# Performance work log

Hardware: AMD Instinct MI355X
Metric: run time of the kernel (lower is better)

## Reference

```python
"""Hybrid bidirectional encoder trunk (DEPTH layers), applied with shared weights to two request groups.

Per layer (pre-RMSNorm everywhere, plain residual adds):
  h = x + 1/2 * SwiGLU_1(rms(x))                       (macaron half-step FFN)
  u = rms(h) @ W_in                                    (one combined input projection, columns partitioned)
  mix = concat[ MLA(u_mla) , HGRN2_bidir(u_hgrn) ]     (parallel head groups, 512 + 512 = 1024 wide)
  h = h + mix @ W_o                                    (one output projection)
  h = h + 1/2 * SwiGLU_2(rms(h))                       (macaron half-step FFN)
  h = h + sigmoid(rms(h) @ W_pg) * (p[l] @ W_pp)       (per-layer input embedding)
final RMSNorm.

Inputs:  x_prompt (BATCH, SEQ, D_MODEL), x_sample (DEC_BATCH, DEC_SEQ, D_MODEL),
         p_prompt (DEPTH, BATCH, SEQ, 256), p_sample (DEPTH, DEC_BATCH, DEC_SEQ, 256), weights.
Outputs: (y_prompt (BATCH, SEQ, D_MODEL), y_sample (DEC_BATCH, DEC_SEQ, D_MODEL)).
"""
import math
import jax, jax.numpy as jnp
from jax import lax

D_MODEL = 1024
BATCH = 2
SEQ = 16384
DEPTH = 1
DEC_BATCH = 16
DEC_SEQ = 4096

PLE_DIM = 256
D_FF = 2816
EPS = 1e-6
MLA_HEADS = 8
QK_NOPE = 64
QK_ROPE = 32
V_HEAD = 64
Q_LORA = 384
KV_LORA = 256
MLA_WIDTH = MLA_HEADS * V_HEAD
ROPE_BASE = 10000.0
Q_BLOCK = 128
HG_HEADS = 4
HG_DK = 128
HG_DV = 128
HG_KDIM = HG_HEADS * HG_DK
HG_WIDTH = HG_HEADS * HG_DV
CHUNK = 64
D_MIX = MLA_WIDTH + HG_WIDTH
IN_SIZES = (Q_LORA, KV_LORA, QK_ROPE, HG_KDIM, HG_WIDTH, HG_KDIM, HG_KDIM, HG_WIDTH)
D_IN = Q_LORA + KV_LORA + QK_ROPE + 3 * HG_KDIM + 2 * HG_WIDTH


def _rms(x, g):
    xf = x.astype(jnp.float32)
    y = xf * lax.rsqrt(jnp.mean(xf * xf, axis=-1, keepdims=True) + EPS)
    return y.astype(x.dtype) * g


def _swiglu(x, wg, wu, wd):
    return (jax.nn.silu(x @ wg) * (x @ wu)) @ wd


def _rope(x, cos, sin):
    x1, x2 = jnp.split(x, 2, axis=-1)
    return jnp.concatenate([x1 * cos - x2 * sin, x1 * sin + x2 * cos], axis=-1)


def _split_cols(u):
    out = []
    start = 0
    for n in IN_SIZES:
        out.append(u[..., start:start + n])
        start += n
    return out


def _mla(c_q, c_kv, k_r, q_norm, kv_norm, w_uq, w_uk, w_uv):
    """Bidirectional multi-head latent attention. c_q (B,S,Q_LORA), c_kv (B,S,KV_LORA), k_r (B,S,QK_ROPE)."""
    B, S, _ = c_q.shape
    q = (_rms(c_q, q_norm) @ w_uq).reshape(B, S, MLA_HEADS, QK_NOPE + QK_ROPE)
    q_nope, q_rope = q[..., :QK_NOPE], q[..., QK_NOPE:]
    ckv = _rms(c_kv, kv_norm)
    k_nope = (ckv @ w_uk).reshape(B, S, MLA_HEADS, QK_NOPE)
    v = (ckv @ w_uv).reshape(B, S, MLA_HEADS, V_HEAD)
    inv_freq = jnp.exp(jnp.arange(0, QK_ROPE, 2, dtype=jnp.float32) * (-math.log(ROPE_BASE) / QK_ROPE))
    ang = jnp.arange(S, dtype=jnp.float32)[:, None] * inv_freq[None, :]
    cos = jnp.cos(ang).astype(c_q.dtype)
    sin = jnp.sin(ang).astype(c_q.dtype)
    q_rope = _rope(q_rope, cos[:, None, :], sin[:, None, :])
    k_r = _rope(k_r, cos, sin)
    nb = S // Q_BLOCK
    qn = q_nope.reshape(B, nb, Q_BLOCK, MLA_HEADS, QK_NOPE).transpose(1, 0, 2, 3, 4)
    qr = q_rope.reshape(B, nb, Q_BLOCK, MLA_HEADS, QK_ROPE).transpose(1, 0, 2, 3, 4)
    scale = (QK_NOPE + QK_ROPE) ** -0.5

    def block(args):
        qn_b, qr_b = args
        s = (jnp.einsum('bqhd,bkhd->bhqk', qn_b, k_nope)
             + jnp.einsum('bqhr,bkr->bhqk', qr_b, k_r))
        pr = jax.nn.softmax(s.astype(jnp.float32) * scale, axis=-1).astype(v.dtype)
        return jnp.einsum('bhqk,bkhd->bqhd', pr, v)

    o = lax.map(block, (qn, qr))
    return o.transpose(1, 0, 2, 3, 4).reshape(B, S, MLA_WIDTH)


def _hgrn_chunk_scan(q, k, v, logf):
    """S_t = diag(f_t) S_{t-1} + k_t v_t^T, o_t = S_t^T q_t, chunkwise. q,k,logf (B,H,S,DK); v (B,H,S,DV)."""
    B, H, S, dk = q.shape
    dv = v.shape[-1]
    n = S // CHUNK

    def chunks(t):
        return t.reshape(B, H, n, CHUNK, t.shape[-1]).transpose(2, 0, 1, 3, 4)

    lower = jnp.tril(jnp.ones((CHUNK, CHUNK), dtype=bool))[:, :, None]

    def step(state, inp):
        qc, kc, vc, gc = inp
        b = jnp.cumsum(gc, axis=2)
        o_inter = jnp.einsum('bhtk,bhkv->bhtv', qc * jnp.exp(b), state)
        diff = b[:, :, :, None, :] - b[:, :, None, :, :]
        dec = jnp.exp(jnp.where(lower, diff, -jnp.inf))
        a = jnp.einsum('bhtsk,bhsk->bhts', qc[:, :, :, None, :] * dec, kc)
        o = o_inter + jnp.einsum('bhts,bhsv->bhtv', a, vc)
        b_last = b[:, :, -1:, :]
        state = (jnp.exp(b_last[:, :, 0, :])[..., None] * state
                 + jnp.einsum('bhsk,bhsv->bhkv', kc * jnp.exp(b_last - b), vc))
        return state, o

    state0 = jnp.zeros((B, H, dk, dv), jnp.float32)
    _, o = lax.scan(step, state0, (chunks(q), chunks(k), chunks(v), chunks(logf)))
    return o.transpose(1, 2, 0, 3, 4).reshape(B, H, S, dv)


def _hgrn(h_q, h_i, h_ff, h_fb, h_g, lb_f, lb_b, o_norm):
    """Bidirectional HGRN2 head group; returns (B,S,HG_WIDTH)."""
    B, S, _ = h_q.shape

    def heads(t):
        return t.astype(jnp.float32).reshape(B, S, HG_HEADS, -1).transpose(0, 2, 1, 3)

    q = heads(jax.nn.silu(h_q))
    v = heads(h_i)

    def decay(h_f, lb):
        z = h_f.astype(jnp.float32)
        lb = lb.astype(jnp.float32)
        f = lb + (1.0 - lb) * jax.nn.sigmoid(z)
        return heads((1.0 - lb) * jax.nn.sigmoid(-z)), heads(jnp.log(f))

    k_f, g_f = decay(h_ff, lb_f)
    k_b, g_b = decay(h_fb, lb_b)
    o_fwd = _hgrn_chunk_scan(q, k_f, v, g_f)
    o_bwd = jnp.flip(_hgrn_chunk_scan(jnp.flip(q, axis=2), jnp.flip(k_b, axis=2),
                                      jnp.flip(v, axis=2), jnp.flip(g_b, axis=2)), axis=2)
    o = o_fwd + o_bwd
    o = (o * lax.rsqrt(jnp.mean(o * o, axis=-1, keepdims=True) + EPS)
         * o_norm.astype(jnp.float32).reshape(HG_HEADS, 1, HG_DV))
    o = o.transpose(0, 2, 1, 3).reshape(B, S, HG_WIDTH).astype(h_q.dtype)
    return o * jax.nn.silu(h_g)


def _trunk(x, p, ffn1_norm, ffn1_wg, ffn1_wu, ffn1_wd, mix_norm, w_in, q_norm, w_uq,
           kv_norm, w_uk, w_uv, hg_lb, hg_norm, w_o, ffn2_norm, ffn2_wg, ffn2_wu, ffn2_wd,
           ple_norm, w_ple_gate, w_ple_proj, final_norm):
    lb = jnp.cumsum(jax.nn.softmax(hg_lb.astype(jnp.float32), axis=1), axis=1)
    h = x
    for l in range(DEPTH):
        h = h + 0.5 * _swiglu(_rms(h, ffn1_norm[l]), ffn1_wg[l], ffn1_wu[l], ffn1_wd[l])
        u = _rms(h, mix_norm[l]) @ w_in[l]
        c_q, c_kv, k_r, h_q, h_i, h_ff, h_fb, h_g = _split_cols(u)
        mix = jnp.concatenate([
            _mla(c_q, c_kv, k_r, q_norm[l], kv_norm[l], w_uq[l], w_uk[l], w_uv[l]),
            _hgrn(h_q, h_i, h_ff, h_fb, h_g, lb[0, l], lb[1, l], hg_norm[l]),
        ], axis=-1)
        h = h + mix @ w_o[l]
        h = h + 0.5 * _swiglu(_rms(h, ffn2_norm[l]), ffn2_wg[l], ffn2_wu[l], ffn2_wd[l])
        gate = jax.nn.sigmoid(_rms(h, ple_norm[l]) @ w_ple_gate[l])
        h = h + gate * (p[l].astype(h.dtype) @ w_ple_proj[l])
    return _rms(h, final_norm)


def setup_inputs(seed: int = 0) -> dict:
    key = jax.random.key(seed)
    ks = jax.random.split(key, 32)
    f32 = jnp.float32

    def nrm(k, shape, fan_in):
        return jax.random.normal(k, shape, f32) * (fan_in ** -0.5)

    def gain(k, shape):
        return 1.0 + 0.05 * jax.random.normal(k, shape, f32)

    L = DEPTH
    return {
        "x_prompt": jax.random.normal(ks[0], (BATCH, SEQ, D_MODEL), f32),
        "x_sample": jax.random.normal(ks[1], (DEC_BATCH, DEC_SEQ, D_MODEL), f32),
        "p_prompt": jax.random.normal(ks[2], (DEPTH, BATCH, SEQ, PLE_DIM), f32),
        "p_sample": jax.random.normal(ks[3], (DEPTH, DEC_BATCH, DEC_SEQ, PLE_DIM), f32),
        "ffn1_norm": gain(ks[4], (L, D_MODEL)),
        "ffn1_wg": nrm(ks[5], (L, D_MODEL, D_FF), D_MODEL),
        "ffn1_wu": nrm(ks[6], (L, D_MODEL, D_FF), D_MODEL),
        "ffn1_wd": nrm(ks[7], (L, D_FF, D_MODEL), D_FF),
        "mix_norm": gain(ks[8], (L, D_MODEL)),
        "w_in": nrm(ks[9], (L, D_MODEL, D_IN), D_MODEL),
        "q_norm": gain(ks[10], (L, Q_LORA)),
        "w_uq": nrm(ks[11], (L, Q_LORA, MLA_HEADS * (QK_NOPE + QK_ROPE)), Q_LORA),
        "kv_norm": gain(ks[12], (L, KV_LORA)),
        "w_uk": nrm(ks[13], (L, KV_LORA, MLA_HEADS * QK_NOPE), KV_LORA),
        "w_uv": nrm(ks[14], (L, KV_LORA, MLA_HEADS * V_HEAD), KV_LORA),
        "hg_lb": 0.5 * jax.random.normal(ks[15], (2, L + 1, HG_KDIM), f32),
        "hg_norm": gain(ks[16], (L, HG_WIDTH)),
        "w_o": nrm(ks[17], (L, D_MIX, D_MODEL), D_MIX),
        "ffn2_norm": gain(ks[18], (L, D_MODEL)),
        "ffn2_wg": nrm(ks[19], (L, D_MODEL, D_FF), D_MODEL),
        "ffn2_wu": nrm(ks[20], (L, D_MODEL, D_FF), D_MODEL),
        "ffn2_wd": nrm(ks[21], (L, D_FF, D_MODEL), D_FF),
        "ple_norm": gain(ks[22], (L, D_MODEL)),
        "w_ple_gate": nrm(ks[23], (L, D_MODEL, D_MODEL), D_MODEL),
        "w_ple_proj": nrm(ks[24], (L, PLE_DIM, D_MODEL), PLE_DIM),
        "final_norm": gain(ks[25], (D_MODEL,)),
    }


def reference(x_prompt, x_sample, p_prompt, p_sample, ffn1_norm, ffn1_wg, ffn1_wu, ffn1_wd,
              mix_norm, w_in, q_norm, w_uq, kv_norm, w_uk, w_uv, hg_lb, hg_norm, w_o,
              ffn2_norm, ffn2_wg, ffn2_wu, ffn2_wd, ple_norm, w_ple_gate, w_ple_proj, final_norm):
    w = (ffn1_norm, ffn1_wg, ffn1_wu, ffn1_wd, mix_norm, w_in, q_norm, w_uq, kv_norm, w_uk, w_uv,
         hg_lb, hg_norm, w_o, ffn2_norm, ffn2_wg, ffn2_wu, ffn2_wd, ple_norm, w_ple_gate,
         w_ple_proj, final_norm)
    y_prompt = _trunk(x_prompt, p_prompt, *w)
    y_sample = _trunk(x_sample, p_sample, *w)
    return (y_prompt, y_sample)
```

## Files before the change

### kernel.hip

```cpp
#include <hip/hip_runtime.h>
#include <hip/hip_cooperative_groups.h>
#include <cstdio>
#include <cstdint>
namespace cg = cooperative_groups;

constexpr int DM = 1024, T_P = 32768, T_ALL = 98304, S_P = 16384, S_S = 4096;
constexpr int DFF = 2816, NGU = 5632, NIN = 3328, NMLA = 768, NHG = 2560, PLE = 256;
constexpr float EPS = 1e-6f;
__device__ __forceinline__ int row_pos(int row) { return row < T_P ? (row & (S_P - 1)) : (row & (S_S - 1)); }

namespace pg8 {
#define PG8_LAS __attribute__((address_space(3)))
typedef unsigned short bf16_t;
typedef short bf16x8 __attribute__((ext_vector_type(8)));
typedef float f32x4 __attribute__((ext_vector_type(4)));
typedef unsigned u32x4 __attribute__((ext_vector_type(4)));
constexpr int BM = 256, BK = 64, HALF = 128, HTB = HALF * BK * 2  , STAGE_BYTES = 8 * HTB, NXCD = 8, WGM = 8;

__host__ __device__ __forceinline__ int lds_byte(int r, int c) { const int st = (r >> 4) * 2 + (c >> 5), rr = r & 15, cc = c & 31, ob = rr * 64 + cc * 2; return st * 1024 + (ob ^ (((ob >> 9) & 1) << 5)); }
__host__ __device__ __forceinline__ void stage_rc(int b, int& R, int& C) { const int st = b / 1024, sb = b % 1024, swz = sb ^ (((sb >> 9) & 1) << 5); R = (st >> 1) * 16 + swz / 64; C = (st & 1) * 32 + (swz % 64) / 2; }
__host__ __device__ __forceinline__ int perm32(int rho) { const int n = rho >> 4, i = rho & 15; return 8 * (i >> 2) + 4 * n + (i & 3); }

struct Unit { int pm, pn; };
struct Gemm { const bf16_t* A; const bf16_t* Bt; int M, N, K, lda, ldb; };

struct StaticOrder {
    int nM, nN, nwg, G, c;
    __host__ __device__ void init(int M, int N, int G_, int c_) { nM = M / BM; nN = N / BM; nwg = nM * nN; G = G_; c = c_; }
    __host__ __device__ bool next(int i, Unit& u) const {
        const long L = (long)i * G + c; if (L >= nwg) return false;
        int wgid = (int)L; { const int q = nwg / NXCD, r = nwg % NXCD, xcd = wgid % NXCD, off = wgid / NXCD; wgid = (xcd < r ? xcd * (q + 1) : r * (q + 1) + (xcd - r) * q) + off; }
        const int nig = WGM * nN, gid = wgid / nig, fm = gid * WGM, gsz = (nM - fm) < WGM ? (nM - fm) : WGM;
        u.pm = fm + ((wgid % nig) % gsz); u.pn = (wgid % nig) / gsz; return true;
    }
    __device__ __forceinline__ void a_ready(const Unit&) const {}
    __device__ __forceinline__ void done(const Unit&) const {}
};
__device__ __forceinline__ unsigned cvt_pk_bf16(float lo, float hi) { unsigned r; asm volatile("v_cvt_pk_bf16_f32 %0, %1, %2" : "=v"(r) : "v"(lo), "v"(hi)); return r; }
typedef unsigned u32x2 __attribute__((ext_vector_type(2)));
__device__ __forceinline__ float bf2f(unsigned short h) { return __uint_as_float(((unsigned)h) << 16); }
__device__ __forceinline__ float fsigmoid(float x) { return __builtin_amdgcn_rcpf(1.0f + __expf(-x)); }
__device__ __forceinline__ float row_sum4(float s) { s += __shfl_xor(s, 16); s += __shfl_xor(s, 32); return s; }

struct EpiSwiGLU {
    static constexpr bool PERM = true, AFTER_DRAIN = false;
    bf16_t* O; const float* ss;
    __device__ __forceinline__ void operator()(const f32x4 (&acc)[2][2][4][2], const Unit& u, int wr, int wc, int fr, int fq) const {
        const int row0 = u.pm * BM + wr * 64 + fr; const int col0 = u.pn * HALF + wc * 32 + 8 * fq;
#pragma unroll
        for (int ai = 0; ai < 2; ++ai)
#pragma unroll
            for (int m = 0; m < 4; ++m) { const int row = row0 + ai * HALF + m * 16; const float r = rsqrtf(ss[row] * (1.0f / 1024.0f) + 1e-6f);
                float v[8];
#pragma unroll
                for (int n = 0; n < 2; ++n)
#pragma unroll
                    for (int j = 0; j < 4; ++j) { const float g = acc[ai][0][m][n][j] * r, uu = acc[ai][1][m][n][j] * r; v[n * 4 + j] = g * fsigmoid(g) * uu; }
                u32x4 w; w.x = cvt_pk_bf16(v[0], v[1]); w.y = cvt_pk_bf16(v[2], v[3]); w.z = cvt_pk_bf16(v[4], v[5]); w.w = cvt_pk_bf16(v[6], v[7]);
                *(u32x4*)(O + (size_t)row * 2816 + col0) = w; }
    }
};
template <int MODE> struct EpiRes {
    static constexpr bool PERM = false, AFTER_DRAIN = false;
    const float* xp; const float* xs; float* out; bf16_t* hb; float* ssout; const float* ssin; const bf16_t* proj;
    __device__ __forceinline__ void operator()(const f32x4 (&acc)[2][2][4][2], const Unit& u, int wr, int wc, int fr, int fq) const {
        const int row0 = u.pm * BM + wr * 64 + fr; const int col0 = u.pn * BM + wc * 32 + 4 * fq;
#pragma unroll
        for (int ai = 0; ai < 2; ++ai)
#pragma unroll
            for (int m = 0; m < 4; ++m) { const int row = row0 + ai * HALF + m * 16; float sq = 0.f; float r3 = 0.f;
                if (MODE == 3) r3 = rsqrtf(ssin[row] * (1.0f / 1024.0f) + 1e-6f);
#pragma unroll
                for (int bj = 0; bj < 2; ++bj)
#pragma unroll
                    for (int n = 0; n < 2; ++n) { const int col = col0 + bj * HALF + n * 16; const size_t off = (size_t)row * 1024 + col; f32x4 b, v;
                        if (MODE == 0) { b = (row < 32768) ? *(const f32x4*)(xp + off) : *(const f32x4*)(xs + (off - (size_t)32768 * 1024)); v = b + acc[ai][bj][m][n] * 0.5f; }
                        else if (MODE == 1) { const u32x2 hb2 = *(const u32x2*)(hb + off); b[0] = __uint_as_float(hb2.x << 16); b[1] = __uint_as_float(hb2.x & 0xffff0000u); b[2] = __uint_as_float(hb2.y << 16); b[3] = __uint_as_float(hb2.y & 0xffff0000u); v = b + acc[ai][bj][m][n]; }
                        else if (MODE == 2) { b = *(const f32x4*)(out + off); v = b + acc[ai][bj][m][n] * 0.5f; }
                        else { b = *(const f32x4*)(out + off); const u32x2 p2 = *(const u32x2*)(proj + off); f32x4 pr; pr[0] = __uint_as_float(p2.x << 16); pr[1] = __uint_as_float(p2.x & 0xffff0000u); pr[2] = __uint_as_float(p2.y << 16); pr[3] = __uint_as_float(p2.y & 0xffff0000u);
                            const f32x4 a = acc[ai][bj][m][n] * r3; f32x4 gt; gt[0] = fsigmoid(a[0]); gt[1] = fsigmoid(a[1]); gt[2] = fsigmoid(a[2]); gt[3] = fsigmoid(a[3]); v = b + gt * pr; }
                        sq += (v[0] * v[0] + v[1] * v[1]) + (v[2] * v[2] + v[3] * v[3]);
                        if (MODE != 0) *(f32x4*)(out + off) = v;
                        if (MODE != 3) { u32x2 w; w.x = cvt_pk_bf16(v[0], v[1]); w.y = cvt_pk_bf16(v[2], v[3]); *(u32x2*)(hb + off) = w; } }
                sq = row_sum4(sq);
                if (fq == 0) atomicAdd(ssout + row, sq); }
    }
};
struct EpiWin {
    static constexpr bool PERM = false, AFTER_DRAIN = false;
    bf16_t* umla; bf16_t* uhg; bf16_t* kr; const float* ss1; float* ssq; float* sskv; const float* ropec; const float* ropes;
    __device__ __forceinline__ void operator()(const f32x4 (&acc)[2][2][4][2], const Unit& u, int wr, int wc, int fr, int fq) const {
        const int row0 = u.pm * BM + wr * 64 + fr; const int pn = u.pn;
        bf16_t* dst; int ld, colt;
        if (pn < 3) { dst = umla; ld = 768; colt = pn * BM; } else { dst = uhg; ld = 2560; colt = (pn - 3) * BM; }
        const int col0 = colt + wc * 32 + 4 * fq;
#pragma unroll
        for (int ai = 0; ai < 2; ++ai)
#pragma unroll
            for (int m = 0; m < 4; ++m) { const int row = row0 + ai * HALF + m * 16; const float r = rsqrtf(ss1[row] * (1.0f / 1024.0f) + 1e-6f);
                float sq0 = 0.f, sq1 = 0.f; f32x4 v[2][2];
#pragma unroll
                for (int bj = 0; bj < 2; ++bj)
#pragma unroll
                    for (int n = 0; n < 2; ++n) { v[bj][n] = acc[ai][bj][m][n] * r; const f32x4 x = v[bj][n]; const float s = (x[0] * x[0] + x[1] * x[1]) + (x[2] * x[2] + x[3] * x[3]); if (bj == 0) sq0 += s; else sq1 += s;
                        u32x2 w; w.x = cvt_pk_bf16(x[0], x[1]); w.y = cvt_pk_bf16(x[2], x[3]); *(u32x2*)(dst + (size_t)row * ld + col0 + bj * HALF + n * 16) = w; }
                if (pn < 3) { float s = (pn == 1) ? sq0 : (sq0 + sq1); s = row_sum4(s); if (fq == 0) atomicAdd((pn == 2 ? sskv : ssq) + row, s); }
                if (pn == 1 && wc == 0) {
                    const int pos = row_pos(row); const f32x4 cs = *(const f32x4*)(ropec + pos * 16 + 4 * fq), sn = *(const f32x4*)(ropes + pos * 16 + 4 * fq);
                    const f32x4 x1 = v[1][0], x2 = v[1][1]; const f32x4 o1 = x1 * cs - x2 * sn, o2 = x1 * sn + x2 * cs;
                    u32x2 w1, w2; w1.x = cvt_pk_bf16(o1[0], o1[1]); w1.y = cvt_pk_bf16(o1[2], o1[3]); w2.x = cvt_pk_bf16(o2[0], o2[1]); w2.y = cvt_pk_bf16(o2[2], o2[3]);
                    *(u32x2*)(kr + (size_t)row * 32 + 4 * fq) = w1; *(u32x2*)(kr + (size_t)row * 32 + 16 + 4 * fq) = w2; } }
    }
};
struct EpiBf {
    static constexpr bool PERM = true, AFTER_DRAIN = false;
    bf16_t* O0; bf16_t* O1; int ld; int split; const float* ss; float inv_n;
    __device__ __forceinline__ void operator()(const f32x4 (&acc)[2][2][4][2], const Unit& u, int wr, int wc, int fr, int fq) const {
        const int row0 = u.pm * BM + wr * 64 + fr; bf16_t* base = O0; int colt = u.pn * BM; if (u.pn >= split) { base = O1; colt = (u.pn - split) * BM; }
        const int col0 = colt + wc * 32 + 8 * fq;
#pragma unroll
        for (int ai = 0; ai < 2; ++ai)
#pragma unroll
            for (int m = 0; m < 4; ++m) { const int row = row0 + ai * HALF + m * 16; const float r = ss ? rsqrtf(ss[row] * inv_n + 1e-6f) : 1.0f;
#pragma unroll
                for (int bj = 0; bj < 2; ++bj) { const f32x4 v0 = acc[ai][bj][m][0] * r, v1 = acc[ai][bj][m][1] * r;
                    u32x4 w; w.x = cvt_pk_bf16(v0[0], v0[1]); w.y = cvt_pk_bf16(v0[2], v0[3]); w.z = cvt_pk_bf16(v1[0], v1[1]); w.w = cvt_pk_bf16(v1[2], v1[3]);
                    *(u32x4*)(base + (size_t)row * ld + col0 + bj * HALF) = w; } }
    }
};
template <class Epi, class Sched, bool ALIGN_EPI = false, bool SP2 = false>
__device__ __forceinline__ void gemm_phase(PG8_LAS unsigned char* lds, const Gemm g, const Sched& S, const Epi& E) {
    int tid_ = threadIdx.x; asm volatile("" : "+v"(tid_)); const int tid = tid_, wid = __builtin_amdgcn_readfirstlane(tid >> 6), lane = tid & 63, wr = wid >> 2, wc = wid & 3, fr = lane & 15, fq = lane >> 4;
    const int K = g.K, nt = K / BK;
    unsigned voffA[2], voffB[2];
#pragma unroll
    for (int i = 0; i < 2; ++i) { int R, C; stage_rc(tid * 16 + i * 8192, R, C); const int Rb = Epi::PERM ? ((R & ~31) + perm32(R & 31)) : R;
        voffA[i] = (unsigned)(R * g.lda + C) * 2u; voffB[i] = (unsigned)(Rb * g.ldb + C) * 2u; }
    const size_t kstep = (size_t)(BK * 2);
    const size_t hstepA = (size_t)HALF * g.lda * 2, hstepB = (size_t)HALF * g.ldb * 2;
    const size_t tstepA = 2 * hstepA, tstepB = 2 * hstepB;
    const unsigned ldsw = (unsigned)wid * 1024u;
    const int aoff = lds_byte(wr * 64 + fr, fq * 8), boff = lds_byte(wc * 32 + fr, fq * 8);
#define PG8_SA(b, h) (((b) * 2 + (h)) * HTB)
#define PG8_SB(b, h) ((4 + (b) * 2 + (h)) * HTB)
#define PG8_STAGE(bufoff, gbase, voff) do { _Pragma("unroll") for (int _i = 0; _i < 2; ++_i) \
        __builtin_amdgcn_global_load_lds((const unsigned*)((const char*)(gbase) + (voff)[_i]), (PG8_LAS unsigned*)(lds + (bufoff) + ldsw + _i * 8192), 16, 0, 0); } while (0)
#define PG8_LDA(dst, b, h) do { _Pragma("unroll") for (int m = 0; m < 4; ++m) _Pragma("unroll") for (int k = 0; k < 2; ++k) dst[m][k] = *(const PG8_LAS bf16x8*)(lds + PG8_SA(b, h) + aoff + m * 2048 + k * 1024); } while (0)
#define PG8_LDB(dst, b, h) do { _Pragma("unroll") for (int n = 0; n < 2; ++n) _Pragma("unroll") for (int k = 0; k < 2; ++k) dst[n][k] = *(const PG8_LAS bf16x8*)(lds + PG8_SB(b, h) + boff + n * 2048 + k * 1024); } while (0)
#define PG8_MMA(ai, bj, At, Bt) do { __builtin_amdgcn_s_setprio(1); _Pragma("unroll") for (int m = 0; m < 4; ++m) _Pragma("unroll") for (int n = 0; n < 2; ++n) _Pragma("unroll") for (int k = 0; k < 2; ++k) \
        acc[ai][bj][m][n] = __builtin_amdgcn_mfma_f32_16x16x32_bf16(Bt[n][k], At[m][k], acc[ai][bj][m][n], 0, 0, 0); __builtin_amdgcn_s_setprio(0); } while (0)
#define PG8_WAIT_V(n) asm volatile("s_waitcnt vmcnt(" #n ")" ::: "memory")
#define PG8_WAIT_L(n) asm volatile("s_waitcnt lgkmcnt(" #n ")" ::: "memory")
#define PG8_BAR __builtin_amdgcn_s_barrier()
#define PG8_SCHED __builtin_amdgcn_sched_barrier(0)
    Unit cur, nxt; int ui = 0;
    if (!S.next(0, cur)) return;
    f32x4 acc[2][2][4][2];
#pragma unroll
    for (int a = 0; a < 2; ++a)
#pragma unroll
        for (int b = 0; b < 2; ++b)
#pragma unroll
            for (int m = 0; m < 4; ++m)
#pragma unroll
                for (int n = 0; n < 2; ++n) acc[a][b][m][n] = (f32x4){0.f, 0.f, 0.f, 0.f};
    bf16x8 At[4][2], B0[2][2], B1[2][2];
    const char* cA = (const char*)g.A + (size_t)cur.pm * tstepA; const char* cB = (const char*)g.Bt + (size_t)cur.pn * tstepB;
    S.a_ready(cur);
    if constexpr (SP2) {
        PG8_STAGE(PG8_SB(0, 0), cB, voffB); PG8_STAGE(PG8_SB(0, 1), cB + hstepB, voffB); PG8_STAGE(PG8_SA(0, 0), cA, voffA); PG8_STAGE(PG8_SA(0, 1), cA + hstepA, voffA);
        if (wr == 1) PG8_BAR;
        PG8_WAIT_V(2); PG8_BAR;
        PG8_STAGE(PG8_SB(1, 0), cB + kstep, voffB); PG8_STAGE(PG8_SA(1, 0), cA + kstep, voffA); PG8_STAGE(PG8_SB(1, 1), cB + hstepB + kstep, voffB);
        PG8_WAIT_V(6); PG8_BAR;
    } else {
        PG8_STAGE(PG8_SB(0, 0), cB, voffB); PG8_STAGE(PG8_SA(0, 0), cA, voffA); PG8_STAGE(PG8_SB(0, 1), cB + hstepB, voffB); PG8_STAGE(PG8_SA(0, 1), cA + hstepA, voffA);
        if (wr == 1) PG8_BAR;
        PG8_WAIT_V(4); PG8_BAR;
        PG8_STAGE(PG8_SB(1, 0), cB + kstep, voffB); PG8_STAGE(PG8_SA(1, 0), cA + kstep, voffA); PG8_STAGE(PG8_SB(1, 1), cB + hstepB + kstep, voffB);
        PG8_WAIT_V(6); PG8_BAR;
    }
    for (;;) {
        const bool has_next = S.next(ui + 1, nxt);
        const char* nA = has_next ? (const char*)g.A + (size_t)nxt.pm * tstepA : cA; const char* nB = has_next ? (const char*)g.Bt + (size_t)nxt.pn * tstepB : cB;
        for (int t = 0; t < nt; t += 2) {
            const bool last = (t == nt - 2);
            const char* a1 = cA + (size_t)(t + 1) * kstep;
            const char* a2 = last ? nA : cA + (size_t)(t + 2) * kstep; const char* b2 = last ? nB : cB + (size_t)(t + 2) * kstep;
            const char* a3 = a2 + kstep; const char* b3 = b2 + kstep;
            if (last && has_next) S.a_ready(nxt);
            if constexpr (SP2) {
            PG8_LDB(B0, 0, 0); PG8_LDB(B1, 0, 1); PG8_SCHED; PG8_LDA(At, 0, 0); PG8_STAGE(PG8_SA(1, 1), a1 + hstepA, voffA);
            PG8_WAIT_V(8); PG8_WAIT_L(0); PG8_BAR; PG8_MMA(0, 0, At, B0); PG8_MMA(0, 1, At, B1); PG8_BAR; PG8_SCHED;
            PG8_LDA(At, 0, 1); PG8_STAGE(PG8_SB(0, 0), b2, voffB); PG8_STAGE(PG8_SB(0, 1), b2 + hstepB, voffB); PG8_STAGE(PG8_SA(0, 0), a2, voffA);
            PG8_WAIT_V(8); PG8_WAIT_L(0); PG8_BAR; PG8_MMA(1, 0, At, B0); PG8_MMA(1, 1, At, B1); PG8_BAR; PG8_SCHED;
            PG8_LDB(B0, 1, 0); PG8_LDB(B1, 1, 1); PG8_SCHED; PG8_LDA(At, 1, 0); PG8_STAGE(PG8_SA(0, 1), a2 + hstepA, voffA);
            PG8_WAIT_V(8); PG8_WAIT_L(0); PG8_BAR; PG8_MMA(0, 0, At, B0); PG8_MMA(0, 1, At, B1); PG8_BAR; PG8_SCHED;
            PG8_LDA(At, 1, 1); PG8_STAGE(PG8_SB(1, 0), b3, voffB); PG8_STAGE(PG8_SB(1, 1), b3 + hstepB, voffB); PG8_STAGE(PG8_SA(1, 0), a3, voffA);
            PG8_WAIT_V(8); PG8_WAIT_L(0); PG8_BAR; PG8_MMA(1, 0, At, B0); PG8_MMA(1, 1, At, B1); PG8_BAR; PG8_SCHED;
            } else {
            PG8_LDB(B0, 0, 0); PG8_SCHED; PG8_LDA(At, 0, 0); PG8_STAGE(PG8_SA(1, 1), a1 + hstepA, voffA);
            PG8_WAIT_L(8); PG8_BAR; PG8_WAIT_L(0); PG8_MMA(0, 0, At, B0); PG8_BAR; PG8_SCHED;
            PG8_LDB(B1, 0, 1); PG8_STAGE(PG8_SB(0, 0), b2, voffB);
            PG8_BAR; PG8_WAIT_L(0); PG8_MMA(0, 1, At, B1); PG8_BAR;
            PG8_LDA(At, 0, 1); PG8_STAGE(PG8_SA(0, 0), a2, voffA);
            PG8_BAR; PG8_WAIT_L(0); PG8_MMA(1, 0, At, B0); PG8_BAR; PG8_SCHED;
            PG8_STAGE(PG8_SB(0, 1), b2 + hstepB, voffB);
            PG8_WAIT_V(6); PG8_BAR; PG8_MMA(1, 1, At, B1); PG8_BAR;
            PG8_LDB(B0, 1, 0); PG8_SCHED; PG8_LDA(At, 1, 0); PG8_STAGE(PG8_SA(0, 1), a2 + hstepA, voffA);
            PG8_WAIT_L(8); PG8_BAR; PG8_WAIT_L(0); PG8_MMA(0, 0, At, B0); PG8_BAR; PG8_SCHED;
            PG8_LDB(B1, 1, 1); PG8_STAGE(PG8_SB(1, 0), b3, voffB);
            PG8_BAR; PG8_WAIT_L(0); PG8_MMA(0, 1, At, B1); PG8_BAR;
            PG8_LDA(At, 1, 1); PG8_STAGE(PG8_SA(1, 0), a3, voffA);
            PG8_BAR; PG8_WAIT_L(0); PG8_MMA(1, 0, At, B0); PG8_BAR; PG8_SCHED;
            PG8_STAGE(PG8_SB(1, 1), b3 + hstepB, voffB);
            PG8_WAIT_V(6); PG8_BAR; PG8_MMA(1, 1, At, B1); PG8_BAR;
            }
        }
        if constexpr (ALIGN_EPI) { if (wr == 0) PG8_BAR; }
        if constexpr (!Epi::AFTER_DRAIN) { E(acc, cur, wr, wc, fr, fq); S.done(cur); }
        if (!has_next) break;
#pragma unroll
        for (int a = 0; a < 2; ++a)
#pragma unroll
            for (int b = 0; b < 2; ++b)
#pragma unroll
                for (int m = 0; m < 4; ++m)
#pragma unroll
                    for (int n = 0; n < 2; ++n) acc[a][b][m][n] = (f32x4){0.f, 0.f, 0.f, 0.f};
        cur = nxt; cA = nA; cB = nB; ++ui;
        if constexpr (ALIGN_EPI) { if (wr == 1) PG8_BAR; }
    }
    PG8_WAIT_V(0);
    if constexpr (!ALIGN_EPI) { if (wr == 0) PG8_BAR; }
    PG8_BAR;
    if constexpr (Epi::AFTER_DRAIN) { E.fused(acc, cur, wr, wc, fr, fq, lds, wid, lane); S.done(cur); }
#undef PG8_SA
#undef PG8_SB
#undef PG8_STAGE
#undef PG8_LDA
#undef PG8_LDB
#undef PG8_MMA
#undef PG8_WAIT_V
#undef PG8_WAIT_L
#undef PG8_BAR
#undef PG8_SCHED
}
}

namespace att {
typedef unsigned short bf16_t;
using bf16x8 = __attribute__((ext_vector_type(8))) short;
using s16x4  = __attribute__((ext_vector_type(4))) short;
using f32x16 = __attribute__((ext_vector_type(16))) float;
using u32x4  = __attribute__((ext_vector_type(4))) unsigned;
constexpr int NW = 8, QBLK = 32, KVBLK = 64;
constexpr float SCALE = 0.10206207261596575f;
constexpr float THR = 8.f;
constexpr int LDQ = 768, LDKN = 512, LDKR = 32, LDV = 512, LDO = 1024;
constexpr int SHM_V = 64 * 128 * 2, SHM_K = 64 * 128 * 2;
#define KSWZ(row, colB) ((row) * 256 + ((colB) ^ (((row) & 7) << 4)))
#define SBAR() __builtin_amdgcn_sched_barrier(0)
__device__ __forceinline__ int crow(int r, int hi) { return (r & 3) + 8 * (r >> 2) + 4 * hi; }
__device__ __forceinline__ unsigned cvtpk(float lo, float hi) { unsigned r; asm volatile("v_cvt_pk_bf16_f32 %0, %1, %2" : "=v"(r) : "v"(lo), "v"(hi)); return r; }
__device__ __forceinline__ void partialSM(f32x16& p0, f32x16& p1, float& m_reg, float& mn, float& alpha) {
  constexpr float C = SCALE * 1.4426950408889634f;
  float pmax = p0[0];
#pragma unroll
  for (int r = 1; r < 16; ++r) pmax = fmaxf(pmax, p0[r]);
#pragma unroll
  for (int r = 0; r < 16; ++r) pmax = fmaxf(pmax, p1[r]);
  { auto rr = __builtin_amdgcn_permlane32_swap(__float_as_uint(pmax), __float_as_uint(pmax), false, false);
    pmax = fmaxf(__uint_as_float(rr[0]), __uint_as_float(rr[1])); }
  if (__builtin_expect(__all(pmax - m_reg <= THR / SCALE), 1)) { mn = m_reg; alpha = 1.f; }
  else { mn = fmaxf(m_reg, pmax); alpha = __builtin_amdgcn_exp2f((m_reg - mn) * C); m_reg = mn; }
  float mnC = -mn * C;
#pragma unroll
  for (int r = 0; r < 16; ++r) p0[r] = fmaf(p0[r], C, mnC);
#pragma unroll
  for (int r = 0; r < 16; ++r) p1[r] = fmaf(p1[r], C, mnC);
#pragma unroll
  for (int r = 0; r < 16; ++r) p0[r] = __builtin_amdgcn_exp2f(p0[r]);
}
__device__ __forceinline__ void finishSM(f32x16& p0, f32x16& p1, float alpha, float& l_reg, bf16x8& pa0, bf16x8& pa1, bf16x8& pa2, bf16x8& pa3) {
#pragma unroll
  for (int r = 0; r < 16; ++r) p1[r] = __builtin_amdgcn_exp2f(p1[r]);
  float ps = 0;
#pragma unroll
  for (int r = 0; r < 16; ++r) ps += p0[r];
#pragma unroll
  for (int r = 0; r < 16; ++r) ps += p1[r];
  { auto rr = __builtin_amdgcn_permlane32_swap(__float_as_uint(ps), __float_as_uint(ps), false, false);
    ps = __uint_as_float(rr[0]) + __uint_as_float(rr[1]); }
  l_reg = l_reg * alpha + ps;
#define PK4(P, BASE, OUT) do { unsigned a0 = cvtpk(P[BASE + 0], P[BASE + 1]), a1 = cvtpk(P[BASE + 2], P[BASE + 3]);   \
    unsigned b0 = cvtpk(P[BASE + 4], P[BASE + 5]), b1 = cvtpk(P[BASE + 6], P[BASE + 7]);                              \
    auto r0 = __builtin_amdgcn_permlane32_swap(a0, b0, false, false); auto r1 = __builtin_amdgcn_permlane32_swap(a1, b1, false, false); \
    u32x4 w = {r0[0], r1[0], r0[1], r1[1]}; OUT = *reinterpret_cast<bf16x8*>(&w); } while (0)
  PK4(p0, 0, pa0); PK4(p0, 8, pa1); PK4(p1, 0, pa2); PK4(p1, 8, pa3);
#undef PK4
}
__device__ __forceinline__ void qkt(f32x16& p0, f32x16& p1, const bf16_t* Ks, const bf16x8* qr, int r32, int hi) {
  p0 = f32x16{}; p1 = f32x16{};
#pragma unroll
  for (int d0 = 0; d0 < 6; ++d0) { int cb = (d0 * 16 + hi * 8) * 2;
    bf16x8 b0 = *reinterpret_cast<const bf16x8*>((const char*)Ks + KSWZ(r32, cb));
    bf16x8 b1 = *reinterpret_cast<const bf16x8*>((const char*)Ks + KSWZ(32 + r32, cb));
    p0 = __builtin_amdgcn_mfma_f32_32x32x16_bf16(b0, qr[d0], p0, 0, 0, 0);
    p1 = __builtin_amdgcn_mfma_f32_32x32x16_bf16(b1, qr[d0], p1, 0, 0, 0); }
}
__device__ __forceinline__ int v_st(int k, int c) { const int kk = (k & ~0xC) | ((k & 4) << 1) | ((k & 8) >> 1); return ((kk >> 3) * 4 + (c >> 5)) * 512 + ((kk & 7) * 32 + (c & 31)) * 2; }
__device__ __forceinline__ int v_rd_base(int lane) { return ((lane & 3) << 3) | (((lane >> 2) & 3) << 6) | (((lane >> 4) & 1) << 5) | (((lane >> 5) & 1) << 8); }
constexpr int v_rd_off(int d0, int ks, int half) { return d0 * 512 + ks * 4096 + half * 2048; }
template <int OFF> __device__ __forceinline__ s16x4 tr_read(int vb) {
  s16x4 r; asm volatile("ds_read_b64_tr_b16 %0, %1 offset:%2" : "=&v"(r) : "v"(vb), "i"(OFF) : "memory"); return r;
}
template <int D0> __device__ __forceinline__ void pv_one(f32x16& od, int vb, bf16x8 pa0, bf16x8 pa1, bf16x8 pa2, bf16x8 pa3) {
  const s16x4 l0 = tr_read<v_rd_off(D0, 0, 0)>(vb), h0 = tr_read<v_rd_off(D0, 0, 1)>(vb), l1 = tr_read<v_rd_off(D0, 1, 0)>(vb), h1 = tr_read<v_rd_off(D0, 1, 1)>(vb);
  const s16x4 l2 = tr_read<v_rd_off(D0, 2, 0)>(vb), h2 = tr_read<v_rd_off(D0, 2, 1)>(vb), l3 = tr_read<v_rd_off(D0, 3, 0)>(vb), h3 = tr_read<v_rd_off(D0, 3, 1)>(vb);
  asm volatile("s_waitcnt lgkmcnt(0)" ::: "memory"); SBAR();
#define PK(L, H) (bf16x8){L[0], L[1], L[2], L[3], H[0], H[1], H[2], H[3]}
  od = __builtin_amdgcn_mfma_f32_32x32x16_bf16(pa0, PK(l0, h0), od, 0, 0, 0);
  od = __builtin_amdgcn_mfma_f32_32x32x16_bf16(pa1, PK(l1, h1), od, 0, 0, 0);
  od = __builtin_amdgcn_mfma_f32_32x32x16_bf16(pa2, PK(l2, h2), od, 0, 0, 0);
  od = __builtin_amdgcn_mfma_f32_32x32x16_bf16(pa3, PK(l3, h3), od, 0, 0, 0);
#undef PK
}
__device__ __forceinline__ void pv_d0(f32x16* o, int vb, bf16x8 pa0, bf16x8 pa1, bf16x8 pa2, bf16x8 pa3) {
  pv_one<0>(o[0], vb, pa0, pa1, pa2, pa3); pv_one<1>(o[1], vb, pa0, pa1, pa2, pa3);
}
__device__ __forceinline__ void attn_unit(const bf16_t* __restrict__ Qb, const bf16_t* __restrict__ KNh, const bf16_t* __restrict__ KRb, const bf16_t* __restrict__ Vh,
                                          bf16_t* __restrict__ Ob, int seq, int qrow0, const float* __restrict__ ropec, const float* __restrict__ ropes, char* lds) {
  int tid_ = threadIdx.x; asm volatile("" : "+v"(tid_)); const int tid = tid_, wid = __builtin_amdgcn_readfirstlane(tid >> 6), lane = tid & 63, r32 = lane & 31, hi = lane >> 5;
  bf16_t* V_lds = (bf16_t*)lds; bf16_t* K_lds = (bf16_t*)(lds + 2 * SHM_V);
  float* ws = (float*)(lds + 2 * SHM_V + 2 * SHM_K) + wid * 64; float* li_l = ws; float* al_l = ws + 32;
  float m_reg = -1e30f, l_reg = 0; f32x16 o[2] = {}; bf16x8 qr[6];
  const bf16_t* Qw = Qb + (long)(wid * QBLK + r32) * LDQ + hi * 8;
#pragma unroll
  for (int d0 = 0; d0 < 6; ++d0) qr[d0] = *reinterpret_cast<const bf16x8*>(Qw + d0 * 16);
  {
    const int pos = row_pos(qrow0 + wid * QBLK + r32); const float* cp = ropec + pos * 16 + 8 * hi; const float* sp = ropes + pos * 16 + 8 * hi;
    unsigned w1[4], w2[4];
#pragma unroll
    for (int e = 0; e < 8; e += 2) { float o1[2], o2[2];
#pragma unroll
      for (int f = 0; f < 2; ++f) { const float x1 = __uint_as_float(((unsigned)(unsigned short)qr[4][e + f]) << 16), x2 = __uint_as_float(((unsigned)(unsigned short)qr[5][e + f]) << 16); const float c = cp[e + f], s = sp[e + f];
        o1[f] = x1 * c - x2 * s; o2[f] = x1 * s + x2 * c; }
      w1[e >> 1] = cvtpk(o1[0], o1[1]); w2[e >> 1] = cvtpk(o2[0], o2[1]); }
    u32x4 v1 = {w1[0], w1[1], w1[2], w1[3]}, v2 = {w2[0], w2[1], w2[2], w2[3]}; qr[4] = *reinterpret_cast<bf16x8*>(&v1); qr[5] = *reinterpret_cast<bf16x8*>(&v2); }
  const int sr = tid >> 4, sc = (tid & 15) * 8, vst0 = v_st(sr, sc), vst1 = v_st(32 + sr, sc);
  const bf16_t* kp = (sc < 64) ? (KNh + sc) : (KRb + ((sc - 64) & 31)); const int kld = (sc < 64) ? LDKN : LDKR;
  const bf16_t* vp = Vh + (sc & 63);
  const int vb0 = (int)(uintptr_t)V_lds + v_rd_base(lane);
  struct { bf16x8 vs0, vs1, ks0, ks1; } sr_[2];
#define SLOAD(i, k0) do { sr_[i].vs0 = *reinterpret_cast<const bf16x8*>(&vp[(long)((k0) + sr) * LDV]); sr_[i].vs1 = *reinterpret_cast<const bf16x8*>(&vp[(long)((k0) + 32 + sr) * LDV]); \
    sr_[i].ks0 = *reinterpret_cast<const bf16x8*>(&kp[(long)((k0) + sr) * kld]); sr_[i].ks1 = *reinterpret_cast<const bf16x8*>(&kp[(long)((k0) + 32 + sr) * kld]); } while (0)
#define SWRITE(b, i) do { *(bf16x8*)((char*)V_lds + (b) * SHM_V + vst0) = sr_[i].vs0;          \
    *(bf16x8*)((char*)V_lds + (b) * SHM_V + vst1) = sr_[i].vs1; int kc = sc * 2;               \
    *(bf16x8*)((char*)K_lds + (b) * SHM_K + KSWZ(sr, kc)) = sr_[i].ks0;                       \
    *(bf16x8*)((char*)K_lds + (b) * SHM_K + KSWZ(32 + sr, kc)) = sr_[i].ks1; } while (0)
#define SWAIT() asm volatile("s_waitcnt vmcnt(4)" ::: "memory")
#define RESC(a) do { if (__any((a) < 1.f)) { if (hi == 0) al_l[r32] = (a); asm volatile("s_waitcnt lgkmcnt(0)" ::: "memory"); \
    _Pragma("unroll") for (int d = 0; d < 2; ++d) _Pragma("unroll") for (int r = 0; r < 16; ++r) o[d][r] *= al_l[crow(r, hi)]; } } while (0)
  f32x16 pA0, pA1, pB0, pB1; float mnA, mnB, alA, alB; bf16x8 pa0, pa1, pa2, pa3; const int NT = seq / KVBLK;
  constexpr int SE = 0, SO = 1;
  SLOAD(SE, 0); asm volatile("s_waitcnt vmcnt(0)" ::: "memory"); SWRITE(0, SE); __syncthreads();
  qkt(pA0, pA1, K_lds, qr, r32, hi); partialSM(pA0, pA1, m_reg, mnA, alA);
  SLOAD(SO, KVBLK); if (2 < NT) SLOAD(SE, 2 * KVBLK);
  SWAIT(); SWRITE(1, SO); __syncthreads();
  for (int j = 1; j + 1 < NT; j += 2) {
    SBAR(); qkt(pB0, pB1, (bf16_t*)((char*)K_lds + SHM_K), qr, r32, hi);
    finishSM(pA0, pA1, alA, l_reg, pa0, pa1, pa2, pa3); SBAR();
    SLOAD(SO, (j + 2) * KVBLK); SBAR();
    pv_d0(o, vb0, pa0, pa1, pa2, pa3); partialSM(pB0, pB1, m_reg, mnB, alB);
    __syncthreads(); SWAIT(); SWRITE(0, SE);
    RESC(alB); __syncthreads();
    SBAR(); qkt(pA0, pA1, K_lds, qr, r32, hi);
    finishSM(pB0, pB1, alB, l_reg, pa0, pa1, pa2, pa3); SBAR();
    if (j + 3 < NT) SLOAD(SE, (j + 3) * KVBLK); SBAR();
    pv_d0(o, vb0 + (int)SHM_V, pa0, pa1, pa2, pa3); partialSM(pA0, pA1, m_reg, mnA, alA);
    __syncthreads(); SWAIT(); SWRITE(1, SO);
    RESC(alA); __syncthreads();
  }
  SBAR(); qkt(pB0, pB1, (bf16_t*)((char*)K_lds + SHM_K), qr, r32, hi);
  finishSM(pA0, pA1, alA, l_reg, pa0, pa1, pa2, pa3); SBAR();
  pv_d0(o, vb0, pa0, pa1, pa2, pa3); partialSM(pB0, pB1, m_reg, mnB, alB);
  __syncthreads(); RESC(alB);
  finishSM(pB0, pB1, alB, l_reg, pa0, pa1, pa2, pa3); SBAR();
  pv_d0(o, vb0 + (int)SHM_V, pa0, pa1, pa2, pa3);
  if (hi == 0) li_l[r32] = l_reg; asm volatile("s_waitcnt lgkmcnt(0)" ::: "memory");
  float rli[16];
#pragma unroll
  for (int r = 0; r < 16; ++r) rli[r] = __builtin_amdgcn_rcpf(li_l[crow(r, hi)]);
  bf16_t* Ow = Ob + (long)(wid * QBLK) * LDO;
#pragma unroll
  for (int r = 0; r < 16; ++r) { int orow = crow(r, hi);
#pragma unroll
    for (int d0 = 0; d0 < 2; ++d0) { const unsigned w = cvtpk(o[d0][r] * rli[r], 0.f); Ow[(long)orow * LDO + d0 * 32 + r32] = (bf16_t)(w & 0xffffu); } }
  __syncthreads();
#undef SLOAD
#undef SWRITE
#undef SWAIT
#undef RESC
}
#undef KSWZ
#undef SBAR
}
namespace hg {
typedef unsigned short bf16_t;
using bf16x8 = __attribute__((ext_vector_type(8))) short;
using f32x16 = __attribute__((ext_vector_type(16))) float;
using f32x4  = __attribute__((ext_vector_type(4))) float;
using u32x4  = __attribute__((ext_vector_type(4))) unsigned;
#define SWZ256(row, colB) ((row) * 256 + ((colB) ^ (((row) & 7) << 4)))
#define SWZ128(row, colB) ((row) * 128 + ((colB) ^ (((row) & 7) << 4)))
constexpr int L_ST = 0, L_QH = 32768, L_KH = 49152, L_KT = 65536, L_VT = 81920, L_GB = 98304, L_SEG = 131072, L_DD = 133120, L_LB = 133632;
__device__ __forceinline__ int crow(int r, int hi) { return (r & 3) + 8 * (r >> 2) + 4 * hi; }
__device__ __forceinline__ unsigned cvtpk(float lo, float hi) { unsigned r; asm volatile("v_cvt_pk_bf16_f32 %0, %1, %2" : "=v"(r) : "v"(lo), "v"(hi)); return r; }
__device__ __forceinline__ float bf2f(unsigned short h) { return __uint_as_float(((unsigned)h) << 16); }
template <int MODE> __device__ __forceinline__ void chain(const bf16_t* __restrict__ U, float* __restrict__ OP, const float* __restrict__ hg_lb, int rowbase, int S, int h, int dir, int tau0, int nchunk,
                                                   const float* __restrict__ slot_in, float* __restrict__ slot_out, float* __restrict__ dseg_out, char* lds) {
  int tid_ = threadIdx.x; asm volatile("" : "+v"(tid_)); const int tid = tid_, wid = __builtin_amdgcn_readfirstlane(tid >> 6), lane = tid & 63, r32 = lane & 31, hi = lane >> 5;
  float* GB = (float*)(lds + L_GB); float* SEG = (float*)(lds + L_SEG); float* DD = (float*)(lds + L_DD); float* LB = (float*)(lds + L_LB);
  char* ST = lds + L_ST; char* QH = lds + L_QH; char* KH = lds + L_KH; char* KT = lds + L_KT; char* VT = lds + L_VT; char* AL = lds + L_GB;
  if (tid < 128) { const float a0 = hg_lb[dir * 1024 + h * 128 + tid], a1 = hg_lb[dir * 1024 + 512 + h * 128 + tid]; LB[tid] = 1.0f / (1.0f + __expf(a1 - a0)); }
  f32x16 sacc[2]; sacc[0] = f32x16{}; sacc[1] = f32x16{};
  if (MODE == 3) {
    if (slot_in) {
#pragma unroll
      for (int i = 0; i < 2; ++i)
#pragma unroll
        for (int r = 0; r < 16; ++r) sacc[i][r] = slot_in[(32 * (wid & 3) + crow(r, hi)) * 128 + 32 * (2 * (wid >> 2) + i) + r32];
    }
#pragma unroll
    for (int i = 0; i < 2; ++i)
#pragma unroll
      for (int r = 0; r < 16; ++r) *(bf16_t*)(ST + SWZ256(32 * (wid & 3) + crow(r, hi), 2 * (32 * (2 * (wid >> 2) + i) + r32))) = (bf16_t)(cvtpk(sacc[i][r], 0.f) & 0xffffu);
  }
  float dseg = 1.0f;
  const int tau = tid >> 3, c0 = (tid & 7) * 16, segt = tau >> 4;
  const bf16_t* Ub = U + (size_t)rowbase * 2560 + h * 128 + c0;
  const size_t offq = 0, offv = 512, offf = (size_t)(2 + dir) * 512;
  float* OPd = OP + (size_t)dir * T_ALL * 512;
  bf16x8 nq0, nq1, nv0, nv1, nf0, nf1;
  { const int t1 = tau0 + tau; const int tok = dir ? (S - 1 - t1) : t1; const bf16_t* p = Ub + (size_t)tok * 2560;
    nq0 = *(const bf16x8*)(p + offq); nq1 = *(const bf16x8*)(p + offq + 8); nv0 = *(const bf16x8*)(p + offv); nv1 = *(const bf16x8*)(p + offv + 8); nf0 = *(const bf16x8*)(p + offf); nf1 = *(const bf16x8*)(p + offf + 8); }
  __syncthreads();
  for (int ci = 0; ci < nchunk; ++ci) {
    const bf16x8 qv[2] = {nq0, nq1}, vv[2] = {nv0, nv1}, fv[2] = {nf0, nf1};
    { const int cn = (ci + 1 < nchunk) ? ci + 1 : ci; const int t2 = tau0 + cn * 64 + tau; const int tok = dir ? (S - 1 - t2) : t2; const bf16_t* p = Ub + (size_t)tok * 2560;
      nq0 = *(const bf16x8*)(p + offq); nq1 = *(const bf16x8*)(p + offq + 8); nv0 = *(const bf16x8*)(p + offv); nv1 = *(const bf16x8*)(p + offv + 8); nf0 = *(const bf16x8*)(p + offf); nf1 = *(const bf16x8*)(p + offf + 8); }
    float qq[16], kk[16];
#pragma unroll
    for (int j = 0; j < 16; ++j) {
      const float z = bf2f((unsigned short)fv[j >> 3][j & 7]); const float x = bf2f((unsigned short)qv[j >> 3][j & 7]);
      const float lbv = LB[c0 + j]; const float sg = __builtin_amdgcn_rcpf(1.0f + __expf(-z)); const float f = lbv + (1.0f - lbv) * sg;
      kk[j] = 1.0f - f; qq[j] = x * __builtin_amdgcn_rcpf(1.0f + __expf(-x));
      GB[tau * 128 + c0 + j] = __logf(f);
    }
    __syncthreads();
    { const int k = tid & 127, seg = tid >> 7; float run = 0.f;
#pragma unroll
      for (int j = 0; j < 16; ++j) { run += GB[(16 * seg + j) * 128 + k]; GB[(16 * seg + j) * 128 + k] = run; }
      SEG[seg * 128 + k] = run; }
    __syncthreads();
    { unsigned qh[8], kh[8];
#pragma unroll
      for (int j = 0; j < 16; j += 2) {
        float g2[2], gl2[2];
#pragma unroll
        for (int e = 0; e < 2; ++e) { const int col = c0 + j + e; const float s0 = SEG[col], s1 = SEG[128 + col], s2 = SEG[256 + col];
          const float off = (segt >= 1 ? s0 : 0.f) + (segt >= 2 ? s1 : 0.f) + (segt >= 3 ? s2 : 0.f);
          g2[e] = GB[tau * 128 + col] + off; gl2[e] = GB[63 * 128 + col] + ((s0 + s1) + s2); }
        const float ea = __expf(g2[0]), eb = __expf(g2[1]);
        qh[j >> 1] = cvtpk(qq[j] * ea, qq[j + 1] * eb);
        kh[j >> 1] = cvtpk(kk[j] * __expf(fminf(-g2[0], 80.f)), kk[j + 1] * __expf(fminf(-g2[1], 80.f)));
        const unsigned kt = cvtpk(kk[j] * __expf(gl2[0] - g2[0]), kk[j + 1] * __expf(gl2[1] - g2[1]));
        *(bf16_t*)(KT + SWZ128(c0 + j, 2 * tau)) = (bf16_t)(kt & 0xffffu); *(bf16_t*)(KT + SWZ128(c0 + j + 1, 2 * tau)) = (bf16_t)(kt >> 16);
        *(bf16_t*)(VT + SWZ128(c0 + j, 2 * tau)) = (bf16_t)vv[j >> 3][j & 7]; *(bf16_t*)(VT + SWZ128(c0 + j + 1, 2 * tau)) = (bf16_t)vv[(j + 1) >> 3][(j + 1) & 7];
        if (tau == 63) { DD[c0 + j] = __expf(gl2[0]); DD[c0 + j + 1] = __expf(gl2[1]); }
      }
      *(u32x4*)(QH + SWZ256(tau, 2 * c0)) = (u32x4){qh[0], qh[1], qh[2], qh[3]}; *(u32x4*)(QH + SWZ256(tau, 2 * c0 + 16)) = (u32x4){qh[4], qh[5], qh[6], qh[7]};
      *(u32x4*)(KH + SWZ256(tau, 2 * c0)) = (u32x4){kh[0], kh[1], kh[2], kh[3]}; *(u32x4*)(KH + SWZ256(tau, 2 * c0 + 16)) = (u32x4){kh[4], kh[5], kh[6], kh[7]};
    }
    __syncthreads();
    if (MODE == 3 && wid < 4 && wid != 1) { const int ti = wid >> 1, si = wid & 1; f32x16 a = f32x16{};
#pragma unroll
      for (int k8 = 0; k8 < 8; ++k8) { const int cb = (16 * k8 + 8 * hi) * 2;
        const bf16x8 av = *(const bf16x8*)(QH + SWZ256(32 * ti + r32, cb)); const bf16x8 bv = *(const bf16x8*)(KH + SWZ256(32 * si + r32, cb));
        a = __builtin_amdgcn_mfma_f32_32x32x16_bf16(av, bv, a, 0, 0, 0); }
#pragma unroll
      for (int r = 0; r < 16; ++r) { const int tl = 32 * ti + crow(r, hi), sl = 32 * si + r32; const float val = (sl <= tl) ? a[r] : 0.f;
        *(bf16_t*)(AL + SWZ128(tl, 2 * sl)) = (bf16_t)(cvtpk(val, 0.f) & 0xffffu); } }
    if (MODE == 3) __syncthreads();
    { const int th = wid >> 2, vb = wid & 3;
      if (MODE == 3) { f32x16 o = f32x16{};
      const int nks = th ? 4 : 2;
      for (int ks = 0; ks < nks; ++ks) { const int cb = (16 * ks + 8 * hi) * 2;
        const bf16x8 av = *(const bf16x8*)(AL + SWZ128(32 * th + r32, cb)); const bf16x8 bv = *(const bf16x8*)(VT + SWZ128(32 * vb + r32, cb));
        o = __builtin_amdgcn_mfma_f32_32x32x16_bf16(av, bv, o, 0, 0, 0); }
#pragma unroll
      for (int k8 = 0; k8 < 8; ++k8) { const int cb = (16 * k8 + 8 * hi) * 2;
        const bf16x8 av = *(const bf16x8*)(QH + SWZ256(32 * th + r32, cb)); const bf16x8 bv = *(const bf16x8*)(ST + SWZ256(32 * vb + r32, cb));
        o = __builtin_amdgcn_mfma_f32_32x32x16_bf16(av, bv, o, 0, 0, 0); }
#pragma unroll
      for (int r = 0; r < 16; ++r) { const int t2 = tau0 + ci * 64 + 32 * th + crow(r, hi); const int tok = dir ? (S - 1 - t2) : t2;
        OPd[(size_t)(rowbase + tok) * 512 + h * 128 + 32 * vb + r32] = o[r]; }
      } else { if (tid < 128) dseg *= DD[tid]; }
#pragma unroll
      for (int i = 0; i < 2; ++i) { const int kb = 2 * th + i; const float dk = DD[32 * kb + r32];
#pragma unroll
        for (int r = 0; r < 16; ++r) sacc[i][r] *= dk;
#pragma unroll
        for (int ks = 0; ks < 4; ++ks) { const int cb = (16 * ks + 8 * hi) * 2;
          const bf16x8 av = *(const bf16x8*)(VT + SWZ128(32 * vb + r32, cb)); const bf16x8 bv = *(const bf16x8*)(KT + SWZ128(32 * kb + r32, cb));
          sacc[i] = __builtin_amdgcn_mfma_f32_32x32x16_bf16(av, bv, sacc[i], 0, 0, 0); } }
    }
    __syncthreads();
    if (MODE == 3) { const int th = wid >> 2, vb = wid & 3;
#pragma unroll
      for (int i = 0; i < 2; ++i) { const int kb = 2 * th + i;
#pragma unroll
        for (int r = 0; r < 16; ++r) *(bf16_t*)(ST + SWZ256(32 * vb + crow(r, hi), 2 * (32 * kb + r32))) = (bf16_t)(cvtpk(sacc[i][r], 0.f) & 0xffffu); } }
  }
  if (MODE == 1) {
#pragma unroll
    for (int i = 0; i < 2; ++i)
#pragma unroll
      for (int r = 0; r < 16; ++r) slot_out[(32 * (wid & 3) + crow(r, hi)) * 128 + 32 * (2 * (wid >> 2) + i) + r32] = sacc[i][r];
    if (tid < 128) dseg_out[tid] = dseg;
  }
  __syncthreads();
}
#undef SWZ256
#undef SWZ128
}
typedef unsigned short bf16_t;
typedef float f32x4 __attribute__((ext_vector_type(4)));
typedef unsigned u32x4 __attribute__((ext_vector_type(4)));
typedef unsigned u32x2 __attribute__((ext_vector_type(2)));
typedef short bf16x8 __attribute__((ext_vector_type(8)));
#define LAS __attribute__((address_space(3)))
constexpr size_t MiB = 1u << 20;
constexpr size_t WS_SS = 0;
constexpr size_t WS_ROPEC = 4 * MiB, WS_ROPES = 5 * MiB;
constexpr size_t WS_W1GU = 16 * MiB, WS_W1D = 27 * MiB, WS_WIN = 33 * MiB, WS_WUQ = 40 * MiB, WS_WUKV = 41 * MiB, WS_WO = 42 * MiB, WS_W2GU = 44 * MiB, WS_W2D = 55 * MiB, WS_WPG = 61 * MiB, WS_WPP = 63 * MiB;
constexpr size_t WS_HB = 64 * MiB;
constexpr size_t WS_BIG = 256 * MiB;
constexpr size_t WS_UHG = WS_BIG, WS_UMLA = WS_BIG + 480 * MiB, WS_MIX = WS_BIG + 480 * MiB, WS_ACT = WS_BIG, WS_PROJ = WS_BIG;
constexpr size_t WS_PB = 928 * MiB;
constexpr size_t WS_SLOT = 976 * MiB;
constexpr size_t WS_DSEG = 8 * MiB;
constexpr size_t WS_END = 1024 * MiB;
constexpr size_t DO_Q = 0, DO_KN = 144 * MiB, DO_V = 240 * MiB, DO_KR = 336 * MiB;
constexpr int LDS_BYTES = 147456;

struct Params {
  const float* in[26];
  float* out; unsigned char* ws;
};

__device__ __forceinline__ unsigned f2bf(float f) { unsigned u = __builtin_bit_cast(unsigned, f); return (u + 0x7fffu + ((u >> 16) & 1u)) >> 16; }
__device__ __forceinline__ unsigned pk2(float lo, float hi) { return f2bf(lo) | (f2bf(hi) << 16); }
__device__ __forceinline__ float wave_sum(float v) {
#pragma unroll
  for (int o = 1; o < 64; o <<= 1) v += __shfl_xor(v, o);
  return v;
}
__device__ __forceinline__ void prep_item(const float* W, int ld, int col0, const float* fold, bf16_t* WT, int K, int n0, int k0, float* scr, int lane) {
#pragma unroll 8
  for (int i = 0; i < 32; ++i) { const int kk = 2 * i + (lane >> 5); float v = 0.f; if (W) { v = W[(size_t)(k0 + kk) * ld + col0 + (lane & 31)]; if (fold) v *= fold[k0 + kk]; } scr[kk * 33 + (lane & 31)] = v; }
  asm volatile("s_waitcnt lgkmcnt(0)" ::: "memory");
  const int c = lane & 7;
#pragma unroll
  for (int j = 0; j < 4; ++j) { const int n = (lane >> 3) + 8 * j; const float* s = scr + (8 * c) * 33 + n;
    u32x4 o; o.x = pk2(s[0 * 33], s[1 * 33]); o.y = pk2(s[2 * 33], s[3 * 33]); o.z = pk2(s[4 * 33], s[5 * 33]); o.w = pk2(s[6 * 33], s[7 * 33]);
    *(u32x4*)(WT + (size_t)(n0 + n) * K + k0 + 8 * c) = o; }
  asm volatile("s_waitcnt lgkmcnt(0)" ::: "memory");
}
__device__ __forceinline__ void sincos_d(double x, float& s, float& c) {
  const double TWO_PI = 6.283185307179586476925286766559, INV_2PI = 0.15915494309189533576888376337251;
  double k = __builtin_rint(x * INV_2PI); double r = x - k * TWO_PI;
  const double HALF_PI = 1.5707963267948966192313216916398;
  double q = __builtin_rint(r * 0.63661977236758134308); double y = r - q * HALF_PI; int qi = ((int)q) & 3;
  double y2 = y * y;
  double sp = y * (1.0 + y2 * (-1.0 / 6 + y2 * (1.0 / 120 + y2 * (-1.0 / 5040 + y2 * (1.0 / 362880 + y2 * (-1.0 / 39916800 + y2 * (1.0 / 6227020800.0)))))));
  double cp = 1.0 + y2 * (-0.5 + y2 * (1.0 / 24 + y2 * (-1.0 / 720 + y2 * (1.0 / 40320 + y2 * (-1.0 / 3628800 + y2 * (1.0 / 479001600.0 + y2 * (-1.0 / 87178291200.0)))))));
  double ss, cc;
  if (qi == 0) { ss = sp; cc = cp; } else if (qi == 1) { ss = cp; cc = -sp; } else if (qi == 2) { ss = -sp; cc = -cp; } else { ss = -cp; cc = sp; }
  s = (float)ss; c = (float)cc;
}

__device__ __forceinline__ void p0_prologue(const Params& P, unsigned char* ws, char* lds) {
  int tid_ = threadIdx.x; asm volatile("" : "+v"(tid_)); const int tid = tid_, lane = tid & 63, wave = tid >> 6;
  const int gw = blockIdx.x * 8 + wave, NGW = gridDim.x * 8;
  float* scr = (float*)(lds + wave * 16384);
  constexpr int NJ = 10;
  const int jN[NJ] = {NGU, 1024, NIN, 768, 1024, 1024, NGU, 1024, 1024, 1024};
  const int jK[NJ] = {1024, DFF, 1024, 384, 256, 1024, 1024, DFF, 1024, 256};
  int total = 0;
#pragma unroll
  for (int j = 0; j < NJ; ++j) total += (jN[j] / 32) * (jK[j] / 64);
  for (int it = gw; it < total; it += NGW) {
    int r = it, job = 0;
#pragma unroll
    for (int j = 0; j < NJ; ++j) { const int cnt = (jN[j] / 32) * (jK[j] / 64); if (job == j && r >= cnt) { r -= cnt; job = j + 1; } }
    int N = 0, K = 0;
#pragma unroll
    for (int j = 0; j < NJ; ++j) if (job == j) { N = jN[j]; K = jK[j]; }
    const int nblk = N / 32, kb = r / nblk, nb = r % nblk, k0 = 64 * kb, n0 = 32 * nb;
    const float* W = nullptr; int ld = 0, col0 = 0; const float* fold = nullptr; bf16_t* WT = nullptr;
    if (job == 0 || job == 6) { const int t = n0 >> 8, half = (n0 >> 7) & 1, j0 = n0 & 127; const int b = (job == 0) ? 5 : 19;
      W = P.in[b + half]; ld = DFF; col0 = 128 * t + j0; fold = P.in[(job == 0) ? 4 : 18]; WT = (bf16_t*)(ws + ((job == 0) ? WS_W1GU : WS_W2GU)); }
    else if (job == 1 || job == 7) { W = P.in[(job == 1) ? 7 : 21]; ld = 1024; col0 = n0; WT = (bf16_t*)(ws + ((job == 1) ? WS_W1D : WS_W2D)); }
    else if (job == 2) { ld = 3232; fold = P.in[8]; WT = (bf16_t*)(ws + WS_WIN); W = P.in[9];
      if (n0 < 384) col0 = n0; else if (n0 < 416) col0 = 640 + (n0 - 384); else if (n0 < 512) W = nullptr; else if (n0 < 768) col0 = 384 + (n0 - 512); else col0 = 672 + (n0 - 768); }
    else if (job == 3) { W = P.in[11]; ld = 768; col0 = n0; fold = P.in[10]; WT = (bf16_t*)(ws + WS_WUQ); }
    else if (job == 4) { if (n0 < 512) { W = P.in[13]; col0 = n0; } else { W = P.in[14]; col0 = n0 - 512; } ld = 512; fold = P.in[12]; WT = (bf16_t*)(ws + WS_WUKV); }
    else if (job == 5) { W = P.in[17]; ld = 1024; col0 = n0; WT = (bf16_t*)(ws + WS_WO); }
    else if (job == 8) { W = P.in[23]; ld = 1024; col0 = n0; fold = P.in[22]; WT = (bf16_t*)(ws + WS_WPG); }
    else { W = P.in[24]; ld = 1024; col0 = n0; WT = (bf16_t*)(ws + WS_WPP); }
    prep_item(W, ld, col0, fold, WT, K, n0, k0, scr, lane);
  }
  float* ss = (float*)(ws + WS_SS); bf16_t* HB = (bf16_t*)(ws + WS_HB); bf16_t* PB = (bf16_t*)(ws + WS_PB);
  for (int m = gw; m < T_ALL; m += NGW) {
    const float* xr = (m < T_P) ? P.in[0] + (size_t)m * DM : P.in[1] + (size_t)(m - T_P) * DM;
    const f32x4* x4 = (const f32x4*)xr + lane; float s = 0.f; f32x4 v[4];
#pragma unroll
    for (int j = 0; j < 4; ++j) { v[j] = x4[64 * j]; s += (v[j][0] * v[j][0] + v[j][1] * v[j][1]) + (v[j][2] * v[j][2] + v[j][3] * v[j][3]); }
    s = wave_sum(s);
    u32x2* o8 = (u32x2*)(HB + (size_t)m * DM) + lane;
#pragma unroll
    for (int j = 0; j < 4; ++j) { u32x2 w; w.x = pk2(v[j][0], v[j][1]); w.y = pk2(v[j][2], v[j][3]); o8[64 * j] = w; }
    const float* pr = (m < T_P) ? P.in[2] + (size_t)m * PLE : P.in[3] + (size_t)(m - T_P) * PLE;
    const f32x4 pv = ((const f32x4*)pr)[lane]; u32x2 w; w.x = pk2(pv[0], pv[1]); w.y = pk2(pv[2], pv[3]); ((u32x2*)(PB + (size_t)m * PLE))[lane] = w;
    if (lane < 7) ss[(size_t)lane * T_ALL + m] = (lane == 0) ? s : 0.f;
  }
  float* rc = (float*)(ws + WS_ROPEC); float* rs = (float*)(ws + WS_ROPES);
  for (int e = blockIdx.x * 512 + tid; e < S_P * 16; e += gridDim.x * 512) {
    const int pos = e >> 4, i = e & 15;
    const float cst = (float)(-9.210340371976184 / 32.0); const float arg = (float)(2 * i) * cst;
    const double a = (double)arg; const double nn = __builtin_rint(a * 1.4426950408889634); const double rr = a - nn * 0.69314718055994530942;
    double ex = 1.0 + rr * (1.0 + rr * (0.5 + rr * (1.0 / 6 + rr * (1.0 / 24 + rr * (1.0 / 120 + rr * (1.0 / 720 + rr * (1.0 / 5040 + rr * (1.0 / 40320 + rr * (1.0 / 362880 + rr * (1.0 / 3628800 + rr * (1.0 / 39916800)))))))))));
    ex = ex * __builtin_ldexp(1.0, (int)nn);
    const float invf = (float)ex; const float ang = (float)pos * invf;
    float sv, cv; sincos_d((double)ang, sv, cv); rc[e] = cv; rs[e] = sv;
  }
}
__device__ __forceinline__ void hg_combine(const float* OP, const bf16_t* U, const float* hg_norm, bf16_t* MIX) {
  int tid_ = threadIdx.x; asm volatile("" : "+v"(tid_)); const int lane = tid_ & 63, wave = tid_ >> 6; const int gw = blockIdx.x * 8 + wave, NGW = gridDim.x * 8;
  f32x4 gn0 = *(const f32x4*)(hg_norm + 8 * lane), gn1 = *(const f32x4*)(hg_norm + 8 * lane + 4);
  for (int m = gw; m < T_ALL; m += NGW) {
    const float* a = OP + (size_t)m * 512 + 8 * lane; const float* b = a + (size_t)T_ALL * 512;
    f32x4 o0 = *(const f32x4*)a + *(const f32x4*)b, o1 = *(const f32x4*)(a + 4) + *(const f32x4*)(b + 4);
    float s = (o0[0] * o0[0] + o0[1] * o0[1]) + (o0[2] * o0[2] + o0[3] * o0[3]) + (o1[0] * o1[0] + o1[1] * o1[1]) + (o1[2] * o1[2] + o1[3] * o1[3]);
    s += __shfl_xor(s, 1); s += __shfl_xor(s, 2); s += __shfl_xor(s, 4); s += __shfl_xor(s, 8);
    const float r = rsqrtf(s * (1.0f / 128.0f) + EPS);
    const bf16x8 g = *(const bf16x8*)(U + (size_t)m * 2560 + 2048 + 8 * lane);
    float ov[8] = {o0[0], o0[1], o0[2], o0[3], o1[0], o1[1], o1[2], o1[3]}; float gnv[8] = {gn0[0], gn0[1], gn0[2], gn0[3], gn1[0], gn1[1], gn1[2], gn1[3]};
    unsigned w[4];
#pragma unroll
    for (int j = 0; j < 8; j += 2) { float r2[2];
#pragma unroll
      for (int e = 0; e < 2; ++e) { const float x = __uint_as_float(((unsigned)(unsigned short)g[j + e]) << 16); const float sl = x * __builtin_amdgcn_rcpf(1.0f + __expf(-x)); r2[e] = ov[j + e] * r * gnv[j + e] * sl; }
      w[j >> 1] = pk2(r2[0], r2[1]); }
    *(u32x4*)(MIX + (size_t)m * 1024 + 512 + 8 * lane) = (u32x4){w[0], w[1], w[2], w[3]};
  }
}
__device__ __forceinline__ void final_norm(float* out, const float* ss4, const float* fn) {
  int tid_ = threadIdx.x; asm volatile("" : "+v"(tid_)); const int lane = tid_ & 63, wave = tid_ >> 6; const int gw = blockIdx.x * 8 + wave, NGW = gridDim.x * 8;
  f32x4 g[4];
#pragma unroll
  for (int j = 0; j < 4; ++j) g[j] = ((const f32x4*)fn)[lane + 64 * j];
  for (int m = gw; m < T_ALL; m += NGW) {
    const float r = rsqrtf(ss4[m] * (1.0f / 1024.0f) + EPS);
    f32x4* p = (f32x4*)(out + (size_t)m * DM) + lane;
#pragma unroll
    for (int j = 0; j < 4; ++j) { const f32x4 v = p[64 * j]; p[64 * j] = v * r * g[j]; }
  }
}

#define GSYNC() cg::this_grid().sync()

template <class Epi> __device__ __forceinline__ void run_gemm(LAS unsigned char* lds, const bf16_t* A, int lda, const bf16_t* Bt, int ldb, int N, int K, const Epi& E) {
  pg8::Gemm g{A, Bt, T_ALL, N, K, lda, ldb}; pg8::StaticOrder S; S.init(T_ALL, N, (int)gridDim.x, (int)blockIdx.x);
  pg8::gemm_phase<Epi, pg8::StaticOrder, true, true>(lds, g, S, E);
}

__global__ void __launch_bounds__(512, 2) mk_fwd(Params P) {
  extern __shared__ __attribute__((aligned(16))) unsigned char lds[];
  unsigned char* ws = P.ws; float* out = P.out; unsigned char* dob = (unsigned char*)P.out;
  LAS unsigned char* l3 = (LAS unsigned char*)lds;
  float* ss = (float*)(ws + WS_SS);
  float* ss0 = ss, *ss1 = ss + T_ALL, *ss2 = ss + 2 * (size_t)T_ALL, *ss3 = ss + 3 * (size_t)T_ALL, *ss4 = ss + 4 * (size_t)T_ALL, *ssq = ss + 5 * (size_t)T_ALL, *sskv = ss + 6 * (size_t)T_ALL;
  const float* ropec = (const float*)(ws + WS_ROPEC); const float* ropes = (const float*)(ws + WS_ROPES);
  bf16_t* HB = (bf16_t*)(ws + WS_HB); bf16_t* ACT = (bf16_t*)(ws + WS_ACT); bf16_t* UHG = (bf16_t*)(ws + WS_UHG); bf16_t* UMLA = (bf16_t*)(ws + WS_UMLA);
  bf16_t* MIX = (bf16_t*)(ws + WS_MIX); bf16_t* PROJ = (bf16_t*)(ws + WS_PROJ); bf16_t* PB = (bf16_t*)(ws + WS_PB);
  bf16_t* Qb = (bf16_t*)(dob + DO_Q); bf16_t* KN = (bf16_t*)(dob + DO_KN); bf16_t* Vb = (bf16_t*)(dob + DO_V); bf16_t* KR = (bf16_t*)(dob + DO_KR);

  p0_prologue(P, ws, (char*)lds);
  GSYNC();
  { pg8::EpiSwiGLU E{ACT, ss0}; run_gemm(l3, HB, 1024, (const bf16_t*)(ws + WS_W1GU), 1024, NGU, 1024, E); }
  GSYNC();
  { pg8::EpiRes<0> E{P.in[0], P.in[1], out, HB, ss1, nullptr, nullptr}; run_gemm(l3, ACT, DFF, (const bf16_t*)(ws + WS_W1D), DFF, 1024, DFF, E); }
  GSYNC();
  { pg8::EpiWin E{UMLA, UHG, KR, ss1, ssq, sskv, ropec, ropes}; run_gemm(l3, HB, 1024, (const bf16_t*)(ws + WS_WIN), 1024, NIN, 1024, E); }
  GSYNC();
  { pg8::EpiBf E{Qb, Qb, 768, 1000, ssq, 1.0f / 384.0f}; run_gemm(l3, UMLA, 768, (const bf16_t*)(ws + WS_WUQ), 384, 768, 384, E); }
  { pg8::EpiBf E{KN, Vb, 512, 2, sskv, 1.0f / 256.0f}; run_gemm(l3, UMLA + 512, 768, (const bf16_t*)(ws + WS_WUKV), 256, 1024, 256, E); }
  GSYNC();
  {
    const int G = gridDim.x, bx = blockIdx.x;
    if (G == 256) {
      const int xcd = bx & 7, idx = bx >> 3;
      for (int i = 0; i < 12; ++i) {
        int rowbase, seq, h, qb;
        if (i < 4) { const int pair = 2 * xcd + (i >> 1); const int b = pair >> 3; h = pair & 7; qb = idx * 2 + (i & 1); rowbase = b * S_P; seq = S_P; }
        else { const int j = i - 4; const int pair = 16 * xcd + 2 * j + (idx >> 4); const int b = pair >> 3; h = pair & 7; qb = idx & 15; rowbase = T_P + b * S_S; seq = S_S; }
        att::attn_unit(Qb + (size_t)(rowbase + qb * 256) * 768 + h * 96, KN + (size_t)rowbase * 512 + h * 64, KR + (size_t)rowbase * 32, Vb + (size_t)rowbase * 512 + h * 64,
                       MIX + (size_t)(rowbase + qb * 256) * 1024 + h * 64, seq, rowbase + qb * 256, ropec, ropes, (char*)lds);
      }
    } else {
      for (int u = bx; u < 3072; u += G) {
        int rowbase, seq, h, qb;
        if (u < 1024) { const int pair = u >> 6; const int b = pair >> 3; h = pair & 7; qb = u & 63; rowbase = b * S_P; seq = S_P; }
        else { const int v = u - 1024; const int pair = v >> 4; const int b = pair >> 3; h = pair & 7; qb = v & 15; rowbase = T_P + b * S_S; seq = S_S; }
        att::attn_unit(Qb + (size_t)(rowbase + qb * 256) * 768 + h * 96, KN + (size_t)rowbase * 512 + h * 64, KR + (size_t)rowbase * 32, Vb + (size_t)rowbase * 512 + h * 64,
                       MIX + (size_t)(rowbase + qb * 256) * 1024 + h * 64, seq, rowbase + qb * 256, ropec, ropes, (char*)lds);
      }
    }
  }
  GSYNC();
  {
    float* SLOT = (float*)(ws + WS_SLOT); float* DSEG = (float*)(ws + WS_DSEG);
    for (int u = blockIdx.x; u < 768; u += gridDim.x) {
      int chainid, seg, nseg;
      if (u < 256) { chainid = u >> 4; seg = u & 15; nseg = 16; } else { const int u2 = u - 256; chainid = 16 + (u2 >> 2); seg = u2 & 3; nseg = 4; }
      if (seg == nseg - 1) continue;
      int rowbase, S, h, dir;
      if (chainid < 16) { const int b = chainid >> 3; h = (chainid >> 1) & 3; dir = chainid & 1; rowbase = b * S_P; S = S_P; }
      else { const int c2 = chainid - 16; const int b = c2 >> 3; h = (c2 >> 1) & 3; dir = c2 & 1; rowbase = T_P + b * S_S; S = S_S; }
      hg::chain<1>(UHG, out, P.in[15], rowbase, S, h, dir, seg * 1024, 16, nullptr, SLOT + (size_t)u * 16384, DSEG + (size_t)u * 128, (char*)lds);
    }
  }
  GSYNC();
  {
    float* SLOT = (float*)(ws + WS_SLOT); const float* DSEG = (const float*)(ws + WS_DSEG);
    int tid_ = threadIdx.x; asm volatile("" : "+v"(tid_));
    for (int e = blockIdx.x * 512 + tid_; e < 144 * 16384; e += gridDim.x * 512) {
      const int chainid = e >> 14, el = e & 16383, k = el & 127;
      int u0, nseg; if (chainid < 16) { u0 = chainid * 16; nseg = 16; } else { u0 = 256 + (chainid - 16) * 4; nseg = 4; }
      float Sv = 0.f;
      for (int s = 1; s < nseg; ++s) { float* sl = SLOT + (size_t)(u0 + s - 1) * 16384 + el; Sv = DSEG[(size_t)(u0 + s - 1) * 128 + k] * Sv + *sl; *sl = Sv; }
    }
  }
  GSYNC();
  {
    const float* SLOT = (const float*)(ws + WS_SLOT);
    for (int u = blockIdx.x; u < 768; u += gridDim.x) {
      int chainid, seg;
      if (u < 256) { chainid = u >> 4; seg = u & 15; } else { const int u2 = u - 256; chainid = 16 + (u2 >> 2); seg = u2 & 3; }
      int rowbase, S, h, dir;
      if (chainid < 16) { const int b = chainid >> 3; h = (chainid >> 1) & 3; dir = chainid & 1; rowbase = b * S_P; S = S_P; }
      else { const int c2 = chainid - 16; const int b = c2 >> 3; h = (c2 >> 1) & 3; dir = c2 & 1; rowbase = T_P + b * S_S; S = S_S; }
      hg::chain<3>(UHG, out, P.in[15], rowbase, S, h, dir, seg * 1024, 16, seg ? SLOT + (size_t)(u - 1) * 16384 : nullptr, nullptr, nullptr, (char*)lds);
    }
  }
  GSYNC();
  hg_combine(out, UHG, P.in[16], MIX);
  GSYNC();
  { pg8::EpiRes<1> E{nullptr, nullptr, out, HB, ss2, nullptr, nullptr}; run_gemm(l3, MIX, 1024, (const bf16_t*)(ws + WS_WO), 1024, 1024, 1024, E); }
  GSYNC();
  { pg8::EpiSwiGLU E{ACT, ss2}; run_gemm(l3, HB, 1024, (const bf16_t*)(ws + WS_W2GU), 1024, NGU, 1024, E); }
  GSYNC();
  { pg8::EpiRes<2> E{nullptr, nullptr, out, HB, ss3, nullptr, nullptr}; run_gemm(l3, ACT, DFF, (const bf16_t*)(ws + WS_W2D), DFF, 1024, DFF, E); }
  GSYNC();
  { pg8::EpiBf E{PROJ, PROJ, 1024, 1000, nullptr, 0.f}; run_gemm(l3, PB, 256, (const bf16_t*)(ws + WS_WPP), 256, 1024, 256, E); }
  GSYNC();
  { pg8::EpiRes<3> E{nullptr, nullptr, out, HB, ss4, ss3, PROJ}; run_gemm(l3, HB, 1024, (const bf16_t*)(ws + WS_WPG), 1024, 1024, 1024, E); }
  GSYNC();
  final_norm(out, ss4, P.in[25]);
}

extern "C" void kernel_launch(void* const* d_in, const int* in_sizes, int n_in, void* d_out, int out_size, void* d_ws, size_t ws_size, hipStream_t stream) {
  static int grid = 0;
  if (grid == 0) {
    if (n_in != 26 || out_size != T_ALL * DM || ws_size < WS_END) { fprintf(stderr, "kernel_launch: unexpected shapes n_in %d out %d ws %zu\n", n_in, out_size, ws_size); grid = -1; return; }
    int dev = 0, cus = 0, per_cu = 0;
    if (hipGetDevice(&dev) != hipSuccess || hipDeviceGetAttribute(&cus, hipDeviceAttributeMultiprocessorCount, dev) != hipSuccess) { grid = -1; return; }
    if (hipFuncSetAttribute((const void*)mk_fwd, hipFuncAttributeMaxDynamicSharedMemorySize, LDS_BYTES) != hipSuccess) { fprintf(stderr, "kernel_launch: LDS attribute failed\n"); grid = -1; return; }
    if (hipOccupancyMaxActiveBlocksPerMultiprocessor(&per_cu, (const void*)mk_fwd, 512, LDS_BYTES) != hipSuccess || per_cu < 1) { fprintf(stderr, "kernel_launch: occupancy query says %d\n", per_cu); per_cu = 1; }
    (void)hipGetLastError();
    grid = cus;
  }
  if (grid < 0) return;
  Params p{};
  for (int i = 0; i < 26; ++i) p.in[i] = (const float*)d_in[i];
  p.out = (float*)d_out; p.ws = (unsigned char*)d_ws;
  void* args[] = {&p};
  hipError_t e = hipLaunchCooperativeKernel((void*)mk_fwd, dim3(grid), dim3(512), args, LDS_BYTES, stream);
  if (e != hipSuccess) fprintf(stderr, "cooperative launch failed: %s (grid %d)\n", hipGetErrorString(e), grid);
}
```

Baseline: 9.192 ms.

## Triple-buffer MLA attention K/V, fold softmax scale into Q, compute row sums via MFMA

The attention inner loop now uses three rotating LDS buffers for K/V, which removes one block barrier per half-iteration. The softmax scale and log2e are folded into the Q projection epilogue, and the running max is subtracted by seeding the QK^T MFMA accumulator with -m. This drops the per-element FMA before exp2. Row sums are accumulated with an extra MFMA against a ones vector instead of VALU reductions, and the K/V staging loads are restructured. The HGRN gate buffer also gets a padded stride and a new swizzle to reduce LDS bank conflicts. The cost is more LDS use and extra MFMA work, and the bf16 Q rounding now includes the scale.

```diff
diff --git a/kernel.hip b/kernel.hip
--- a/kernel.hip
+++ b/kernel.hip
@@ -114,14 +114,14 @@
 };
 struct EpiBf {
     static constexpr bool PERM = true, AFTER_DRAIN = false;
-    bf16_t* O0; bf16_t* O1; int ld; int split; const float* ss; float inv_n;
+    bf16_t* O0; bf16_t* O1; int ld; int split; const float* ss; float inv_n; float mul;
     __device__ __forceinline__ void operator()(const f32x4 (&acc)[2][2][4][2], const Unit& u, int wr, int wc, int fr, int fq) const {
         const int row0 = u.pm * BM + wr * 64 + fr; bf16_t* base = O0; int colt = u.pn * BM; if (u.pn >= split) { base = O1; colt = (u.pn - split) * BM; }
         const int col0 = colt + wc * 32 + 8 * fq;
 #pragma unroll
         for (int ai = 0; ai < 2; ++ai)
 #pragma unroll
-            for (int m = 0; m < 4; ++m) { const int row = row0 + ai * HALF + m * 16; const float r = ss ? rsqrtf(ss[row] * inv_n + 1e-6f) : 1.0f;
+            for (int m = 0; m < 4; ++m) { const int row = row0 + ai * HALF + m * 16; const float r = (ss ? rsqrtf(ss[row] * inv_n + 1e-6f) : 1.0f) * mul;
 #pragma unroll
                 for (int bj = 0; bj < 2; ++bj) { const f32x4 v0 = acc[ai][bj][m][0] * r, v1 = acc[ai][bj][m][1] * r;
                     u32x4 w; w.x = cvt_pk_bf16(v0[0], v0[1]); w.y = cvt_pk_bf16(v0[2], v0[3]); w.z = cvt_pk_bf16(v1[0], v1[1]); w.w = cvt_pk_bf16(v1[2], v1[3]);
@@ -263,8 +263,8 @@
 #define SBAR() __builtin_amdgcn_sched_barrier(0)
 __device__ __forceinline__ int crow(int r, int hi) { return (r & 3) + 8 * (r >> 2) + 4 * hi; }
 __device__ __forceinline__ unsigned cvtpk(float lo, float hi) { unsigned r; asm volatile("v_cvt_pk_bf16_f32 %0, %1, %2" : "=v"(r) : "v"(lo), "v"(hi)); return r; }
-__device__ __forceinline__ void partialSM(f32x16& p0, f32x16& p1, float& m_reg, float& mn, float& alpha) {
-  constexpr float C = SCALE * 1.4426950408889634f;
+template <bool FIRST> __device__ __forceinline__ void partialSM(f32x16& p0, f32x16& p1, float& m_ref, f32x16& negm, float& alpha) {
+  constexpr float THR2 = THR * 1.4426950408889634f;
   float pmax = p0[0];
 #pragma unroll
   for (int r = 1; r < 16; ++r) pmax = fmaxf(pmax, p0[r]);
@@ -272,27 +272,22 @@
   for (int r = 0; r < 16; ++r) pmax = fmaxf(pmax, p1[r]);
   { auto rr = __builtin_amdgcn_permlane32_swap(__float_as_uint(pmax), __float_as_uint(pmax), false, false);
     pmax = fmaxf(__uint_as_float(rr[0]), __uint_as_float(rr[1])); }
-  if (__builtin_expect(__all(pmax - m_reg <= THR / SCALE), 1)) { mn = m_reg; alpha = 1.f; }
-  else { mn = fmaxf(m_reg, pmax); alpha = __builtin_amdgcn_exp2f((m_reg - mn) * C); m_reg = mn; }
-  float mnC = -mn * C;
-#pragma unroll
-  for (int r = 0; r < 16; ++r) p0[r] = fmaf(p0[r], C, mnC);
-#pragma unroll
-  for (int r = 0; r < 16; ++r) p1[r] = fmaf(p1[r], C, mnC);
+  alpha = 1.f;
+  if (FIRST || !__builtin_expect(__all(pmax <= THR2), 1)) {
+    const float dl = FIRST ? pmax : fmaxf(pmax, 0.f);
+    m_ref += dl; alpha = FIRST ? 1.f : __builtin_amdgcn_exp2f(-dl);
+#pragma unroll
+    for (int r = 0; r < 16; ++r) { p0[r] -= dl; p1[r] -= dl; }
+#pragma unroll
+    for (int r = 0; r < 16; ++r) negm[r] = -m_ref;
+    asm volatile("" : "+v"(negm));
+  }
 #pragma unroll
   for (int r = 0; r < 16; ++r) p0[r] = __builtin_amdgcn_exp2f(p0[r]);
 }
-__device__ __forceinline__ void finishSM(f32x16& p0, f32x16& p1, float alpha, float& l_reg, bf16x8& pa0, bf16x8& pa1, bf16x8& pa2, bf16x8& pa3) {
+__device__ __forceinline__ void finishSM(f32x16& p0, f32x16& p1, bf16x8& pa0, bf16x8& pa1, bf16x8& pa2, bf16x8& pa3) {
 #pragma unroll
   for (int r = 0; r < 16; ++r) p1[r] = __builtin_amdgcn_exp2f(p1[r]);
-  float ps = 0;
-#pragma unroll
-  for (int r = 0; r < 16; ++r) ps += p0[r];
-#pragma unroll
-  for (int r = 0; r < 16; ++r) ps += p1[r];
-  { auto rr = __builtin_amdgcn_permlane32_swap(__float_as_uint(ps), __float_as_uint(ps), false, false);
-    ps = __uint_as_float(rr[0]) + __uint_as_float(rr[1]); }
-  l_reg = l_reg * alpha + ps;
 #define PK4(P, BASE, OUT) do { unsigned a0 = cvtpk(P[BASE + 0], P[BASE + 1]), a1 = cvtpk(P[BASE + 2], P[BASE + 3]);   \
     unsigned b0 = cvtpk(P[BASE + 4], P[BASE + 5]), b1 = cvtpk(P[BASE + 6], P[BASE + 7]);                              \
     auto r0 = __builtin_amdgcn_permlane32_swap(a0, b0, false, false); auto r1 = __builtin_amdgcn_permlane32_swap(a1, b1, false, false); \
@@ -300,14 +295,13 @@
   PK4(p0, 0, pa0); PK4(p0, 8, pa1); PK4(p1, 0, pa2); PK4(p1, 8, pa3);
 #undef PK4
 }
-__device__ __forceinline__ void qkt(f32x16& p0, f32x16& p1, const bf16_t* Ks, const bf16x8* qr, int r32, int hi) {
-  p0 = f32x16{}; p1 = f32x16{};
+__device__ __forceinline__ void qkt(f32x16& p0, f32x16& p1, const bf16_t* Ks, const bf16x8* qr, const f32x16& negm, int r32, int hi) {
 #pragma unroll
   for (int d0 = 0; d0 < 6; ++d0) { int cb = (d0 * 16 + hi * 8) * 2;
     bf16x8 b0 = *reinterpret_cast<const bf16x8*>((const char*)Ks + KSWZ(r32, cb));
     bf16x8 b1 = *reinterpret_cast<const bf16x8*>((const char*)Ks + KSWZ(32 + r32, cb));
-    p0 = __builtin_amdgcn_mfma_f32_32x32x16_bf16(b0, qr[d0], p0, 0, 0, 0);
-    p1 = __builtin_amdgcn_mfma_f32_32x32x16_bf16(b1, qr[d0], p1, 0, 0, 0); }
+    if (d0 == 0) { p0 = __builtin_amdgcn_mfma_f32_32x32x16_bf16(b0, qr[0], negm, 0, 0, 0); p1 = __builtin_amdgcn_mfma_f32_32x32x16_bf16(b1, qr[0], negm, 0, 0, 0); }
+    else { p0 = __builtin_amdgcn_mfma_f32_32x32x16_bf16(b0, qr[d0], p0, 0, 0, 0); p1 = __builtin_amdgcn_mfma_f32_32x32x16_bf16(b1, qr[d0], p1, 0, 0, 0); } }
 }
 __device__ __forceinline__ int v_st(int k, int c) { const int kk = (k & ~0xC) | ((k & 4) << 1) | ((k & 8) >> 1); return ((kk >> 3) * 4 + (c >> 5)) * 512 + ((kk & 7) * 32 + (c & 31)) * 2; }
 __device__ __forceinline__ int v_rd_base(int lane) { return ((lane & 3) << 3) | (((lane >> 2) & 3) << 6) | (((lane >> 4) & 1) << 5) | (((lane >> 5) & 1) << 8); }
@@ -326,15 +320,18 @@
   od = __builtin_amdgcn_mfma_f32_32x32x16_bf16(pa3, PK(l3, h3), od, 0, 0, 0);
 #undef PK
 }
-__device__ __forceinline__ void pv_d0(f32x16* o, int vb, bf16x8 pa0, bf16x8 pa1, bf16x8 pa2, bf16x8 pa3) {
+__device__ __forceinline__ void pv_d0(f32x16* o, f32x16& osum, int vb, bf16x8 pa0, bf16x8 pa1, bf16x8 pa2, bf16x8 pa3) {
   pv_one<0>(o[0], vb, pa0, pa1, pa2, pa3); pv_one<1>(o[1], vb, pa0, pa1, pa2, pa3);
+  const short one = (short)0x3F80; const bf16x8 ones = {one, one, one, one, one, one, one, one};
+  osum = __builtin_amdgcn_mfma_f32_32x32x16_bf16(pa0, ones, osum, 0, 0, 0); osum = __builtin_amdgcn_mfma_f32_32x32x16_bf16(pa1, ones, osum, 0, 0, 0);
+  osum = __builtin_amdgcn_mfma_f32_32x32x16_bf16(pa2, ones, osum, 0, 0, 0); osum = __builtin_amdgcn_mfma_f32_32x32x16_bf16(pa3, ones, osum, 0, 0, 0);
 }
 __device__ __forceinline__ void attn_unit(const bf16_t* __restrict__ Qb, const bf16_t* __restrict__ KNh, const bf16_t* __restrict__ KRb, const bf16_t* __restrict__ Vh,
                                           bf16_t* __restrict__ Ob, int seq, int qrow0, const float* __restrict__ ropec, const float* __restrict__ ropes, char* lds) {
   int tid_ = threadIdx.x; asm volatile("" : "+v"(tid_)); const int tid = tid_, wid = __builtin_amdgcn_readfirstlane(tid >> 6), lane = tid & 63, r32 = lane & 31, hi = lane >> 5;
-  bf16_t* V_lds = (bf16_t*)lds; bf16_t* K_lds = (bf16_t*)(lds + 2 * SHM_V);
-  float* ws = (float*)(lds + 2 * SHM_V + 2 * SHM_K) + wid * 64; float* li_l = ws; float* al_l = ws + 32;
-  float m_reg = -1e30f, l_reg = 0; f32x16 o[2] = {}; bf16x8 qr[6];
+  bf16_t* V_lds = (bf16_t*)lds; bf16_t* K_lds = (bf16_t*)(lds + 3 * SHM_V);
+  float* ws = (float*)(lds + 3 * SHM_V + 3 * SHM_K) + wid * 64; float* al_l = ws + 32;
+  float m_ref = 0.f; f32x16 o[2] = {}; f32x16 osum = {}; f32x16 negm = {}; asm volatile("" : "+v"(negm)); bf16x8 qr[6];
   const bf16_t* Qw = Qb + (long)(wid * QBLK + r32) * LDQ + hi * 8;
 #pragma unroll
   for (int d0 = 0; d0 < 6; ++d0) qr[d0] = *reinterpret_cast<const bf16x8*>(Qw + d0 * 16);
@@ -348,50 +345,52 @@
         o1[f] = x1 * c - x2 * s; o2[f] = x1 * s + x2 * c; }
       w1[e >> 1] = cvtpk(o1[0], o1[1]); w2[e >> 1] = cvtpk(o2[0], o2[1]); }
     u32x4 v1 = {w1[0], w1[1], w1[2], w1[3]}, v2 = {w2[0], w2[1], w2[2], w2[3]}; qr[4] = *reinterpret_cast<bf16x8*>(&v1); qr[5] = *reinterpret_cast<bf16x8*>(&v2); }
-  const int sr = tid >> 4, sc = (tid & 15) * 8, vst0 = v_st(sr, sc), vst1 = v_st(32 + sr, sc);
-  const bf16_t* kp = (sc < 64) ? (KNh + sc) : (KRb + ((sc - 64) & 31)); const int kld = (sc < 64) ? LDKN : LDKR;
-  const bf16_t* vp = Vh + (sc & 63);
+  const int srow = tid >> 3, sch = tid & 7, srow2 = tid >> 2, sch2 = tid & 3;
+  const bf16_t* kp = KNh + (long)srow * LDKN + 8 * sch; const bf16_t* vp = Vh + (long)srow * LDV + 8 * sch; const bf16_t* rp = KRb + (long)(srow2 & 63) * LDKR + 8 * sch2;
+  const int kst = KSWZ(srow, 16 * sch), vst = v_st(srow, 8 * sch), rst = KSWZ(srow2 & 63, 128 + 16 * sch2);
+  const bool has_r = wid < 4;
+  constexpr int BUF = SHM_V;
   const int vb0 = (int)(uintptr_t)V_lds + v_rd_base(lane);
-  struct { bf16x8 vs0, vs1, ks0, ks1; } sr_[2];
-#define SLOAD(i, k0) do { sr_[i].vs0 = *reinterpret_cast<const bf16x8*>(&vp[(long)((k0) + sr) * LDV]); sr_[i].vs1 = *reinterpret_cast<const bf16x8*>(&vp[(long)((k0) + 32 + sr) * LDV]); \
-    sr_[i].ks0 = *reinterpret_cast<const bf16x8*>(&kp[(long)((k0) + sr) * kld]); sr_[i].ks1 = *reinterpret_cast<const bf16x8*>(&kp[(long)((k0) + 32 + sr) * kld]); } while (0)
-#define SWRITE(b, i) do { *(bf16x8*)((char*)V_lds + (b) * SHM_V + vst0) = sr_[i].vs0;          \
-    *(bf16x8*)((char*)V_lds + (b) * SHM_V + vst1) = sr_[i].vs1; int kc = sc * 2;               \
-    *(bf16x8*)((char*)K_lds + (b) * SHM_K + KSWZ(sr, kc)) = sr_[i].ks0;                       \
-    *(bf16x8*)((char*)K_lds + (b) * SHM_K + KSWZ(32 + sr, kc)) = sr_[i].ks1; } while (0)
-#define SWAIT() asm volatile("s_waitcnt vmcnt(4)" ::: "memory")
+  struct { bf16x8 v, k, r; } sr_[2];
+#define SLOAD(i, k0) do { sr_[i].v = *reinterpret_cast<const bf16x8*>(vp + (long)(k0) * LDV); sr_[i].k = *reinterpret_cast<const bf16x8*>(kp + (long)(k0) * LDKN); \
+    if (has_r) sr_[i].r = *reinterpret_cast<const bf16x8*>(rp + (long)(k0) * LDKR); } while (0)
+#define SWRITE(off, i) do { *(bf16x8*)((char*)V_lds + (off) + vst) = sr_[i].v; *(bf16x8*)((char*)K_lds + (off) + kst) = sr_[i].k; \
+    if (has_r) *(bf16x8*)((char*)K_lds + (off) + rst) = sr_[i].r; } while (0)
+#define SWAIT() do { if (has_r) asm volatile("s_waitcnt vmcnt(3)" ::: "memory"); else asm volatile("s_waitcnt vmcnt(2)" ::: "memory"); } while (0)
 #define RESC(a) do { if (__any((a) < 1.f)) { if (hi == 0) al_l[r32] = (a); asm volatile("s_waitcnt lgkmcnt(0)" ::: "memory"); \
-    _Pragma("unroll") for (int d = 0; d < 2; ++d) _Pragma("unroll") for (int r = 0; r < 16; ++r) o[d][r] *= al_l[crow(r, hi)]; } } while (0)
-  f32x16 pA0, pA1, pB0, pB1; float mnA, mnB, alA, alB; bf16x8 pa0, pa1, pa2, pa3; const int NT = seq / KVBLK;
+    _Pragma("unroll") for (int r = 0; r < 16; ++r) { const float f_ = al_l[crow(r, hi)]; o[0][r] *= f_; o[1][r] *= f_; osum[r] *= f_; } } } while (0)
+#define ROT() do { const int t_ = o_prev; o_prev = o_cur; o_cur = o_next; o_next = t_; } while (0)
+  f32x16 pA0, pA1, pB0, pB1; float alA, alB; bf16x8 pa0, pa1, pa2, pa3; const int NT = seq / KVBLK;
   constexpr int SE = 0, SO = 1;
+  int o_prev = 2 * BUF, o_cur = 0, o_next = BUF;
   SLOAD(SE, 0); asm volatile("s_waitcnt vmcnt(0)" ::: "memory"); SWRITE(0, SE); __syncthreads();
-  qkt(pA0, pA1, K_lds, qr, r32, hi); partialSM(pA0, pA1, m_reg, mnA, alA);
+  qkt(pA0, pA1, K_lds, qr, negm, r32, hi); partialSM<true>(pA0, pA1, m_ref, negm, alA);
   SLOAD(SO, KVBLK); if (2 < NT) SLOAD(SE, 2 * KVBLK);
-  SWAIT(); SWRITE(1, SO); __syncthreads();
+  SWAIT(); SWRITE(BUF, SO); __syncthreads();
+  ROT();
   for (int j = 1; j + 1 < NT; j += 2) {
-    SBAR(); qkt(pB0, pB1, (bf16_t*)((char*)K_lds + SHM_K), qr, r32, hi);
-    finishSM(pA0, pA1, alA, l_reg, pa0, pa1, pa2, pa3); SBAR();
+    SBAR(); qkt(pB0, pB1, (bf16_t*)((char*)K_lds + o_cur), qr, negm, r32, hi);
+    finishSM(pA0, pA1, pa0, pa1, pa2, pa3); SBAR();
     SLOAD(SO, (j + 2) * KVBLK); SBAR();
-    pv_d0(o, vb0, pa0, pa1, pa2, pa3); partialSM(pB0, pB1, m_reg, mnB, alB);
-    __syncthreads(); SWAIT(); SWRITE(0, SE);
-    RESC(alB); __syncthreads();
-    SBAR(); qkt(pA0, pA1, K_lds, qr, r32, hi);
-    finishSM(pB0, pB1, alB, l_reg, pa0, pa1, pa2, pa3); SBAR();
+    pv_d0(o, osum, vb0 + o_prev, pa0, pa1, pa2, pa3); partialSM<false>(pB0, pB1, m_ref, negm, alB);
+    SWAIT(); SWRITE(o_next, SE);
+    RESC(alB); __syncthreads(); ROT();
+    SBAR(); qkt(pA0, pA1, (bf16_t*)((char*)K_lds + o_cur), qr, negm, r32, hi);
+    finishSM(pB0, pB1, pa0, pa1, pa2, pa3); SBAR();
     if (j + 3 < NT) SLOAD(SE, (j + 3) * KVBLK); SBAR();
-    pv_d0(o, vb0 + (int)SHM_V, pa0, pa1, pa2, pa3); partialSM(pA0, pA1, m_reg, mnA, alA);
-    __syncthreads(); SWAIT(); SWRITE(1, SO);
-    RESC(alA); __syncthreads();
-  }
-  SBAR(); qkt(pB0, pB1, (bf16_t*)((char*)K_lds + SHM_K), qr, r32, hi);
-  finishSM(pA0, pA1, alA, l_reg, pa0, pa1, pa2, pa3); SBAR();
-  pv_d0(o, vb0, pa0, pa1, pa2, pa3); partialSM(pB0, pB1, m_reg, mnB, alB);
-  __syncthreads(); RESC(alB);
-  finishSM(pB0, pB1, alB, l_reg, pa0, pa1, pa2, pa3); SBAR();
-  pv_d0(o, vb0 + (int)SHM_V, pa0, pa1, pa2, pa3);
-  if (hi == 0) li_l[r32] = l_reg; asm volatile("s_waitcnt lgkmcnt(0)" ::: "memory");
+    pv_d0(o, osum, vb0 + o_prev, pa0, pa1, pa2, pa3); partialSM<false>(pA0, pA1, m_ref, negm, alA);
+    SWAIT(); SWRITE(o_next, SO);
+    RESC(alA); __syncthreads(); ROT();
+  }
+  SBAR(); qkt(pB0, pB1, (bf16_t*)((char*)K_lds + o_cur), qr, negm, r32, hi);
+  finishSM(pA0, pA1, pa0, pa1, pa2, pa3); SBAR();
+  pv_d0(o, osum, vb0 + o_prev, pa0, pa1, pa2, pa3); partialSM<false>(pB0, pB1, m_ref, negm, alB);
+  RESC(alB);
+  finishSM(pB0, pB1, pa0, pa1, pa2, pa3); SBAR();
+  pv_d0(o, osum, vb0 + o_cur, pa0, pa1, pa2, pa3);
   float rli[16];
 #pragma unroll
-  for (int r = 0; r < 16; ++r) rli[r] = __builtin_amdgcn_rcpf(li_l[crow(r, hi)]);
+  for (int r = 0; r < 16; ++r) rli[r] = __builtin_amdgcn_rcpf(osum[r]);
   bf16_t* Ow = Ob + (long)(wid * QBLK) * LDO;
 #pragma unroll
   for (int r = 0; r < 16; ++r) { int orow = crow(r, hi);
@@ -402,6 +401,7 @@
 #undef SWRITE
 #undef SWAIT
 #undef RESC
+#undef ROT
 }
 #undef KSWZ
 #undef SBAR
@@ -413,8 +413,9 @@
 using f32x4  = __attribute__((ext_vector_type(4))) float;
 using u32x4  = __attribute__((ext_vector_type(4))) unsigned;
 #define SWZ256(row, colB) ((row) * 256 + ((colB) ^ (((row) & 7) << 4)))
-#define SWZ128(row, colB) ((row) * 128 + ((colB) ^ (((row) & 7) << 4)))
-constexpr int L_ST = 0, L_QH = 32768, L_KH = 49152, L_KT = 65536, L_VT = 81920, L_GB = 98304, L_SEG = 131072, L_DD = 133120, L_LB = 133632;
+#define SWZ128(row, colB) ((row) * 128 + ((colB) ^ (((((row) >> 4) ^ (row)) & 7) << 4)))
+constexpr int GS = 132;
+constexpr int L_ST = 0, L_QH = 32768, L_KH = 49152, L_KT = 65536, L_VT = 81920, L_GB = 98304, L_SEG = 98304 + 64 * GS * 4, L_DD = L_SEG + 2048, L_LB = L_DD + 512;
 __device__ __forceinline__ int crow(int r, int hi) { return (r & 3) + 8 * (r >> 2) + 4 * hi; }
 __device__ __forceinline__ unsigned cvtpk(float lo, float hi) { unsigned r; asm volatile("v_cvt_pk_bf16_f32 %0, %1, %2" : "=v"(r) : "v"(lo), "v"(hi)); return r; }
 __device__ __forceinline__ float bf2f(unsigned short h) { return __uint_as_float(((unsigned)h) << 16); }
@@ -456,12 +457,12 @@
       const float z = bf2f((unsigned short)fv[j >> 3][j & 7]); const float x = bf2f((unsigned short)qv[j >> 3][j & 7]);
       const float lbv = LB[c0 + j]; const float sg = __builtin_amdgcn_rcpf(1.0f + __expf(-z)); const float f = lbv + (1.0f - lbv) * sg;
       kk[j] = 1.0f - f; qq[j] = x * __builtin_amdgcn_rcpf(1.0f + __expf(-x));
-      GB[tau * 128 + c0 + j] = __logf(f);
+      GB[tau * GS + c0 + j] = __logf(f);
     }
     __syncthreads();
     { const int k = tid & 127, seg = tid >> 7; float run = 0.f;
 #pragma unroll
-      for (int j = 0; j < 16; ++j) { run += GB[(16 * seg + j) * 128 + k]; GB[(16 * seg + j) * 128 + k] = run; }
+      for (int j = 0; j < 16; ++j) { run += GB[(16 * seg + j) * GS + k]; GB[(16 * seg + j) * GS + k] = run; }
       SEG[seg * 128 + k] = run; }
     __syncthreads();
     { unsigned qh[8], kh[8];
@@ -471,7 +472,7 @@
 #pragma unroll
         for (int e = 0; e < 2; ++e) { const int col = c0 + j + e; const float s0 = SEG[col], s1 = SEG[128 + col], s2 = SEG[256 + col];
           const float off = (segt >= 1 ? s0 : 0.f) + (segt >= 2 ? s1 : 0.f) + (segt >= 3 ? s2 : 0.f);
-          g2[e] = GB[tau * 128 + col] + off; gl2[e] = GB[63 * 128 + col] + ((s0 + s1) + s2); }
+          g2[e] = GB[tau * GS + col] + off; gl2[e] = GB[63 * GS + col] + ((s0 + s1) + s2); }
         const float ea = __expf(g2[0]), eb = __expf(g2[1]);
         qh[j >> 1] = cvtpk(qq[j] * ea, qq[j + 1] * eb);
         kh[j >> 1] = cvtpk(kk[j] * __expf(fminf(-g2[0], 80.f)), kk[j + 1] * __expf(fminf(-g2[1], 80.f)));
@@ -706,8 +707,8 @@
   GSYNC();
   { pg8::EpiWin E{UMLA, UHG, KR, ss1, ssq, sskv, ropec, ropes}; run_gemm(l3, HB, 1024, (const bf16_t*)(ws + WS_WIN), 1024, NIN, 1024, E); }
   GSYNC();
-  { pg8::EpiBf E{Qb, Qb, 768, 1000, ssq, 1.0f / 384.0f}; run_gemm(l3, UMLA, 768, (const bf16_t*)(ws + WS_WUQ), 384, 768, 384, E); }
-  { pg8::EpiBf E{KN, Vb, 512, 2, sskv, 1.0f / 256.0f}; run_gemm(l3, UMLA + 512, 768, (const bf16_t*)(ws + WS_WUKV), 256, 1024, 256, E); }
+  { pg8::EpiBf E{Qb, Qb, 768, 1000, ssq, 1.0f / 384.0f, att::SCALE * 1.4426950408889634f}; run_gemm(l3, UMLA, 768, (const bf16_t*)(ws + WS_WUQ), 384, 768, 384, E); }
+  { pg8::EpiBf E{KN, Vb, 512, 2, sskv, 1.0f / 256.0f, 1.0f}; run_gemm(l3, UMLA + 512, 768, (const bf16_t*)(ws + WS_WUKV), 256, 1024, 256, E); }
   GSYNC();
   {
     const int G = gridDim.x, bx = blockIdx.x;
@@ -775,7 +776,7 @@
   GSYNC();
   { pg8::EpiRes<2> E{nullptr, nullptr, out, HB, ss3, nullptr, nullptr}; run_gemm(l3, ACT, DFF, (const bf16_t*)(ws + WS_W2D), DFF, 1024, DFF, E); }
   GSYNC();
-  { pg8::EpiBf E{PROJ, PROJ, 1024, 1000, nullptr, 0.f}; run_gemm(l3, PB, 256, (const bf16_t*)(ws + WS_WPP), 256, 1024, 256, E); }
+  { pg8::EpiBf E{PROJ, PROJ, 1024, 1000, nullptr, 0.f, 1.0f}; run_gemm(l3, PB, 256, (const bf16_t*)(ws + WS_WPP), 256, 1024, 256, E); }
   GSYNC();
   { pg8::EpiRes<3> E{nullptr, nullptr, out, HB, ss4, ss3, PROJ}; run_gemm(l3, HB, 1024, (const bf16_t*)(ws + WS_WPG), 1024, 1024, 1024, E); }
   GSYNC();
```

After: 8.731 ms. 5.0% less time.
